# Performance work log

Measured on AMD Instinct MI355X. Metric: run time of the kernel, lower is better.

Reference implementation:

```python
"""Hybrid bidirectional encoder layer (macaron SwiGLU + parallel gated token mixers), applied to two request batches with the same weights.

Inputs:
  x_prompt (BATCH, SEQ, D_MODEL), x_sample (DEC_BATCH, DEC_SEQ, D_MODEL), and per-layer weights with a leading DEPTH axis.
Outputs:
  (y_prompt (BATCH, SEQ, D_MODEL), y_sample (DEC_BATCH, DEC_SEQ, D_MODEL))

Layer (sandwich RMSNorm around every sub-layer):
  x += 1/2 * post(SwiGLU_1(pre(x)))
  x += post(W_out[ sig(g_A) * (A(pre(x)) W_A) + sig(g_B) * (B(pre(x)) W_B) ])
  x += 1/2 * post(SwiGLU_2(pre(x)))
  A: LongNet-style dilated sliding-window attention, 3 head groups (window, dilation) in
     {(128,1),(512,4),(2048,16)}, keys gathered by stride on both sides, group outputs mixed by
     their softmax denominators; partial rotary (theta 5e5) on the first quarter of head dims.
  B: 2-D neighbourhood attention on a (ROWS, 64) token grid, min(8,ROWS) x 16 clamped window,
     learned per-head 2-D relative position bias.
"""
import jax, jax.numpy as jnp
from jax import lax

D_MODEL = 1024
BATCH = 2
SEQ = 8192
DEPTH = 1
DEC_BATCH = 2
DEC_SEQ = 16384

HEAD_DIM = 64
DILATED_PAIRS = ((128, 1), (512, 4), (2048, 16))
A_HEADS_PER_GROUP = 4
A_GROUPS = len(DILATED_PAIRS)
A_HEADS = A_HEADS_PER_GROUP * A_GROUPS
A_OUT = A_HEADS_PER_GROUP * HEAD_DIM
B_HEADS = 8
A_WIDTH = A_HEADS * HEAD_DIM
B_WIDTH = B_HEADS * HEAD_DIM
GATE_WIDTH = 2 * D_MODEL
IN_WIDTH = 3 * A_WIDTH + 3 * B_WIDTH + GATE_WIDTH
GRID_W = 64
NA_ROWS = 8
NA_COLS = 16
ROPE_THETA = 500000.0
ROT_DIM = HEAD_DIM // 4
D_FF = 2816
RMS_EPS = 1e-6
NEG = -1e30


def rms_norm(x, g):
    xf = x.astype(jnp.float32)
    y = xf * lax.rsqrt(jnp.mean(xf * xf, axis=-1, keepdims=True) + RMS_EPS)
    return (y * g.astype(jnp.float32)).astype(x.dtype)


def swiglu(h, w_gate, w_up, w_down):
    return (jax.nn.silu(h @ w_gate) * (h @ w_up)) @ w_down


def partial_rotary(x):
    S = x.shape[1]
    half = ROT_DIM // 2
    inv_freq = ROPE_THETA ** (-jnp.arange(0, ROT_DIM, 2, dtype=jnp.float32) / ROT_DIM)
    ang = jnp.arange(S, dtype=jnp.float32)[:, None] * inv_freq[None, :]
    cos = jnp.cos(ang)[None, :, None, :]
    sin = jnp.sin(ang)[None, :, None, :]
    xr = x[..., :ROT_DIM].astype(jnp.float32)
    x1, x2 = xr[..., :half], xr[..., half:]
    rot = jnp.concatenate([x1 * cos - x2 * sin, x2 * cos + x1 * sin], axis=-1).astype(x.dtype)
    return jnp.concatenate([rot, x[..., ROT_DIM:]], axis=-1)


def dilated_window_group(q, k, v, window, dilation):
    """Bidirectional dilated sliding window: query t attends to t + dilation*j, |j| <= R,
    R = window // (2*dilation). Residue classes t = m*dilation + r form subsequences where
    this is a banded window of radius R, swept in blocks of R queries over 3R gathered keys.
    q,k,v: (B, S, H, E). Returns output (B, S, H, E) and log-denominator (B, S, H)."""
    B, S, H, E = q.shape
    R = window // (2 * dilation)
    L = S // dilation
    nb = -(-L // R)
    Lp = nb * R

    def to_sub(x):
        return x.reshape(B, L, dilation, H, E).transpose(0, 2, 1, 3, 4)

    qb = jnp.pad(to_sub(q), ((0, 0), (0, 0), (0, Lp - L), (0, 0), (0, 0)))
    qb = qb.reshape(B, dilation, nb, R, H, E)

    def windows(x):
        xp = jnp.pad(to_sub(x), ((0, 0), (0, 0), (R, Lp - L + R), (0, 0), (0, 0)))
        xb = xp.reshape(B, dilation, nb + 2, R, H, E)
        return jnp.concatenate([xb[:, :, :-2], xb[:, :, 1:-1], xb[:, :, 2:]], axis=3)

    kw = windows(k)
    vw = windows(v)
    s = jnp.einsum('bdnqhe,bdnkhe->bdnhqk', qb, kw).astype(jnp.float32) * (E ** -0.5)
    qpos = (jnp.arange(nb) * R)[:, None] + jnp.arange(R)[None, :]
    kpos = (jnp.arange(nb) * R - R)[:, None] + jnp.arange(3 * R)[None, :]
    valid = (jnp.abs(kpos[:, None, :] - qpos[:, :, None]) <= R) \
        & (kpos >= 0)[:, None, :] & (kpos < L)[:, None, :]
    s = jnp.where(valid[None, None, :, None], s, NEG)
    lse = jax.nn.logsumexp(s, axis=-1)
    p = jnp.exp(s - lse[..., None])
    o = jnp.einsum('bdnhqk,bdnkhe->bdnqhe', p.astype(v.dtype), vw)
    o = o.reshape(B, dilation, Lp, H, E)[:, :, :L]
    o = o.transpose(0, 2, 1, 3, 4).reshape(B, S, H, E)
    lse = lse.transpose(0, 1, 2, 4, 3).reshape(B, dilation, Lp, H)[:, :, :L]
    lse = lse.transpose(0, 2, 1, 3).reshape(B, S, H)
    return o, lse


def neighbourhood_attention(q, k, v, rpb):
    """2-D neighbourhood attention on the (ROWS, GRID_W) grid. q,k,v: (B, S, H, E);
    rpb: (H, 2*NA_ROWS-1, 2*NA_COLS-1). Each grid row of queries gathers its kh key rows."""
    B, S, H, E = q.shape
    rows = S // GRID_W
    kh = min(NA_ROWS, rows)
    qg = q.reshape(B, rows, GRID_W, H, E)
    kg = k.reshape(B, rows, GRID_W, H, E)
    vg = v.reshape(B, rows, GRID_W, H, E)
    ri = jnp.arange(rows)
    rs = jnp.clip(ri - kh // 2, 0, rows - kh)
    row_idx = rs[:, None] + jnp.arange(kh)[None, :]
    k_rows = kg[:, row_idx]
    v_rows = vg[:, row_idx]
    cj = jnp.arange(GRID_W)
    cs = jnp.clip(cj - NA_COLS // 2, 0, GRID_W - NA_COLS)
    col_valid = (cj[None, :] >= cs[:, None]) & (cj[None, :] < cs[:, None] + NA_COLS)
    dr_idx = row_idx - ri[:, None] + (NA_ROWS - 1)
    dc_idx = jnp.clip(cj[None, :] - cj[:, None] + (NA_COLS - 1), 0, 2 * NA_COLS - 2)
    bias = rpb[:, dr_idx[:, None, :, None], dc_idx[None, :, None, :]]
    bias = bias.transpose(1, 0, 2, 3, 4).astype(jnp.float32)
    s = jnp.einsum('brqhe,brakhe->brhqak', qg, k_rows).astype(jnp.float32) * (E ** -0.5)
    s = jnp.where(col_valid[:, None, :], s + bias[None], NEG)
    p = jax.nn.softmax(s.reshape(B, rows, H, GRID_W, kh * GRID_W), axis=-1)
    p = p.reshape(B, rows, H, GRID_W, kh, GRID_W).astype(v.dtype)
    o = jnp.einsum('brhqak,brakhe->brqhe', p, v_rows)
    return o.reshape(B, S, H, E)


def token_mixer(h, w_in, b_gate, rpb, w_branch_a, w_branch_b, w_out):
    B, S, _ = h.shape
    proj = h @ w_in
    o0 = 0
    qa = proj[..., o0:o0 + A_WIDTH].reshape(B, S, A_HEADS, HEAD_DIM); o0 += A_WIDTH
    ka = proj[..., o0:o0 + A_WIDTH].reshape(B, S, A_HEADS, HEAD_DIM); o0 += A_WIDTH
    va = proj[..., o0:o0 + A_WIDTH].reshape(B, S, A_HEADS, HEAD_DIM); o0 += A_WIDTH
    qb = proj[..., o0:o0 + B_WIDTH].reshape(B, S, B_HEADS, HEAD_DIM); o0 += B_WIDTH
    kb = proj[..., o0:o0 + B_WIDTH].reshape(B, S, B_HEADS, HEAD_DIM); o0 += B_WIDTH
    vb = proj[..., o0:o0 + B_WIDTH].reshape(B, S, B_HEADS, HEAD_DIM); o0 += B_WIDTH
    g = proj[..., o0:o0 + GATE_WIDTH] + b_gate

    qa = partial_rotary(qa)
    ka = partial_rotary(ka)
    outs, lses = [], []
    for gi, (window, dilation) in enumerate(DILATED_PAIRS):
        sl = slice(gi * A_HEADS_PER_GROUP, (gi + 1) * A_HEADS_PER_GROUP)
        o, lse = dilated_window_group(qa[:, :, sl], ka[:, :, sl], va[:, :, sl], window, dilation)
        outs.append(o)
        lses.append(lse)
    alpha = jax.nn.softmax(jnp.stack(lses, axis=0), axis=0)
    oa = jnp.sum(alpha[..., None] * jnp.stack(outs, axis=0).astype(jnp.float32), axis=0)
    ya = oa.astype(h.dtype).reshape(B, S, A_OUT) @ w_branch_a

    ob = neighbourhood_attention(qb, kb, vb, rpb)
    yb = ob.reshape(B, S, B_WIDTH) @ w_branch_b

    gates = jax.nn.sigmoid(g.astype(jnp.float32)).astype(h.dtype)
    ga, gb = gates[..., :D_MODEL], gates[..., D_MODEL:]
    return (ga * ya + gb * yb) @ w_out


def encoder_stack(x, ffn1_pre_g, ffn1_post_g, ffn1_w_gate, ffn1_w_up, ffn1_w_down,
                  mix_pre_g, mix_post_g, w_in, b_gate, rpb, w_branch_a, w_branch_b, w_out,
                  ffn2_pre_g, ffn2_post_g, ffn2_w_gate, ffn2_w_up, ffn2_w_down):
    for l in range(DEPTH):
        h = rms_norm(x, ffn1_pre_g[l])
        x = x + 0.5 * rms_norm(swiglu(h, ffn1_w_gate[l], ffn1_w_up[l], ffn1_w_down[l]), ffn1_post_g[l])
        h = rms_norm(x, mix_pre_g[l])
        m = token_mixer(h, w_in[l], b_gate[l], rpb[l], w_branch_a[l], w_branch_b[l], w_out[l])
        x = x + rms_norm(m, mix_post_g[l])
        h = rms_norm(x, ffn2_pre_g[l])
        x = x + 0.5 * rms_norm(swiglu(h, ffn2_w_gate[l], ffn2_w_up[l], ffn2_w_down[l]), ffn2_post_g[l])
    return x


def setup_inputs(seed: int = 0) -> dict:
    key = jax.random.key(seed)
    ks = jax.random.split(key, 20)
    f32 = jnp.float32

    def nrm(k, shape, scale):
        return jax.random.normal(k, shape, f32) * scale

    def gain(k):
        return 1.0 + 0.1 * jax.random.normal(k, (DEPTH, D_MODEL), f32)

    return {
        "x_prompt": jax.random.normal(ks[0], (BATCH, SEQ, D_MODEL), f32),
        "x_sample": jax.random.normal(ks[1], (DEC_BATCH, DEC_SEQ, D_MODEL), f32),
        "ffn1_pre_g": gain(ks[2]),
        "ffn1_post_g": gain(ks[3]),
        "ffn1_w_gate": nrm(ks[4], (DEPTH, D_MODEL, D_FF), D_MODEL ** -0.5),
        "ffn1_w_up": nrm(ks[5], (DEPTH, D_MODEL, D_FF), D_MODEL ** -0.5),
        "ffn1_w_down": nrm(ks[6], (DEPTH, D_FF, D_MODEL), D_FF ** -0.5),
        "mix_pre_g": gain(ks[7]),
        "mix_post_g": gain(ks[8]),
        "w_in": nrm(ks[9], (DEPTH, D_MODEL, IN_WIDTH), D_MODEL ** -0.5),
        "b_gate": nrm(ks[10], (DEPTH, GATE_WIDTH), 0.1),
        "rpb": nrm(ks[11], (DEPTH, B_HEADS, 2 * NA_ROWS - 1, 2 * NA_COLS - 1), 0.5),
        "w_branch_a": nrm(ks[12], (DEPTH, A_OUT, D_MODEL), A_OUT ** -0.5),
        "w_branch_b": nrm(ks[13], (DEPTH, B_WIDTH, D_MODEL), B_WIDTH ** -0.5),
        "w_out": nrm(ks[14], (DEPTH, D_MODEL, D_MODEL), D_MODEL ** -0.5),
        "ffn2_pre_g": gain(ks[15]),
        "ffn2_post_g": gain(ks[16]),
        "ffn2_w_gate": nrm(ks[17], (DEPTH, D_MODEL, D_FF), D_MODEL ** -0.5),
        "ffn2_w_up": nrm(ks[18], (DEPTH, D_MODEL, D_FF), D_MODEL ** -0.5),
        "ffn2_w_down": nrm(ks[19], (DEPTH, D_FF, D_MODEL), D_FF ** -0.5),
    }


def reference(x_prompt, x_sample, ffn1_pre_g, ffn1_post_g, ffn1_w_gate, ffn1_w_up, ffn1_w_down,
              mix_pre_g, mix_post_g, w_in, b_gate, rpb, w_branch_a, w_branch_b, w_out,
              ffn2_pre_g, ffn2_post_g, ffn2_w_gate, ffn2_w_up, ffn2_w_down):
    y_prompt = encoder_stack(x_prompt, ffn1_pre_g, ffn1_post_g, ffn1_w_gate, ffn1_w_up, ffn1_w_down,
                             mix_pre_g, mix_post_g, w_in, b_gate, rpb, w_branch_a, w_branch_b, w_out,
                             ffn2_pre_g, ffn2_post_g, ffn2_w_gate, ffn2_w_up, ffn2_w_down)
    y_sample = encoder_stack(x_sample, ffn1_pre_g, ffn1_post_g, ffn1_w_gate, ffn1_w_up, ffn1_w_down,
                             mix_pre_g, mix_post_g, w_in, b_gate, rpb, w_branch_a, w_branch_b, w_out,
                             ffn2_pre_g, ffn2_post_g, ffn2_w_gate, ffn2_w_up, ffn2_w_down)
    return (y_prompt, y_sample)
```

## Files before the change

kernel.hip:

```cpp
#include <hip/hip_runtime.h>
#include <hip/hip_cooperative_groups.h>
#include <cstdio>
#include <cstdint>
namespace cg = cooperative_groups;

#define LAS __attribute__((address_space(3)))
typedef unsigned short bf16_t;
typedef short bf16x8 __attribute__((ext_vector_type(8)));
typedef short s16x4 __attribute__((ext_vector_type(4)));
typedef float f32x4 __attribute__((ext_vector_type(4)));
typedef float f32x16 __attribute__((ext_vector_type(16)));
typedef unsigned u32x4 __attribute__((ext_vector_type(4)));
typedef unsigned u32x2 __attribute__((ext_vector_type(2)));

constexpr int DM = 1024, FF = 2816, TALL = 49152, TP = 16384, TC = 16384, NCH = 3;
constexpr int INW = 5888, GOFF = 3840;
constexpr int NWAVES = 8, NTHR = 512;
constexpr float RMS_EPS = 1e-6f;
constexpr float LOG2E = 1.4426950408889634f;
constexpr float QSCALE = 0.125f * LOG2E;
constexpr float NEGBIG = -1e30f;

constexpr size_t MiB = 1u << 20;
constexpr size_t WS_WGU1 = 0, WS_WD1 = 11 * MiB, WS_WIN = 16 * MiB + MiB / 2, WS_WA = 28 * MiB, WS_WB = 28 * MiB + MiB / 2, WS_WOUT = 29 * MiB + MiB / 2,
                 WS_WGU2 = 31 * MiB + MiB / 2, WS_WD2 = 42 * MiB + MiB / 2, WS_ROPE = 48 * MiB, WS_LSE = 49 * MiB;
constexpr size_t WS_H = 50 * MiB;
constexpr size_t WS_A1 = 146 * MiB;
constexpr size_t WS_D = WS_H;
constexpr size_t WS_XB = 410 * MiB;
constexpr size_t WS_BAR = 506 * MiB;
constexpr size_t WS_END = 507 * MiB;
constexpr size_t WS_PROJ = 146 * MiB;
constexpr size_t WS_OG = 330 * MiB;
constexpr size_t WS_OA = 354 * MiB;
constexpr size_t WS_OB = 362 * MiB;
constexpr size_t WS_Z = 378 * MiB;

#ifndef STOP_AFTER
#define STOP_AFTER 99
#endif
#ifndef SKIP_A
#define SKIP_A 0
#endif
#ifndef SKIP_B
#define SKIP_B 0
#endif
constexpr int LDS_BYTES = 131072 + 16384;

typedef float f32x2_t __attribute__((ext_vector_type(2))); typedef __bf16 bf16x2_t __attribute__((ext_vector_type(2)));
__device__ __forceinline__ unsigned cvt_pk_bf16(float lo, float hi) { f32x2_t v = {lo, hi}; bf16x2_t b = __builtin_convertvector(v, bf16x2_t); return __builtin_bit_cast(unsigned, b); }
__device__ __forceinline__ float bf_lo(unsigned u) { return __uint_as_float(u << 16); }
__device__ __forceinline__ float bf_hi(unsigned u) { return __uint_as_float(u & 0xffff0000u); }
__device__ __forceinline__ float fexp2(float x) { return __builtin_amdgcn_exp2f(x); }
__device__ __forceinline__ float frcp(float x) { return __builtin_amdgcn_rcpf(x); }
__device__ __forceinline__ float sigmoidf_(float x) { return frcp(1.0f + fexp2(-x * LOG2E)); }
__device__ __forceinline__ float wave_sum(float v) {
#pragma unroll
    for (int o = 1; o < 64; o <<= 1) v += __shfl_xor(v, o);
    return v;
}

namespace pg8 {
constexpr int BM = 256, BK = 64, HALF = 128, HTB = HALF * BK * 2, STAGE_BYTES = 8 * HTB, NXCD = 8, WGM = 8;
__host__ __device__ __forceinline__ int lds_byte(int r, int c) { const int st = (r >> 4) * 2 + (c >> 5), rr = r & 15, cc = c & 31, ob = rr * 64 + cc * 2; return st * 1024 + (ob ^ (((ob >> 9) & 1) << 5)); }
__host__ __device__ __forceinline__ void stage_rc(int b, int& R, int& C) { const int st = b / 1024, sb = b % 1024, swz = sb ^ (((sb >> 9) & 1) << 5); R = (st >> 1) * 16 + swz / 64; C = (st & 1) * 32 + (swz % 64) / 2; }
__host__ __device__ __forceinline__ int perm32(int rho) { const int n = rho >> 4, i = rho & 15; return 8 * (i >> 2) + 4 * n + (i & 3); }

struct Unit { int pm, pn; };
struct Gemm { const bf16_t* A; const bf16_t* Bt; int M, N, K; };

struct StaticOrder {
    int nM, nN, nwg, G, c;
    __device__ void init(int M, int N, int G_, int c_) { nM = M / BM; nN = N / BM; nwg = nM * nN; G = G_; c = c_; }
    __device__ bool next(int i, Unit& u) const {
        const long L = (long)i * G + c; if (L >= nwg) return false;
        int wgid = (int)L; { const int q = nwg / NXCD, r = nwg % NXCD, xcd = wgid % NXCD, off = wgid / NXCD; wgid = (xcd < r ? xcd * (q + 1) : r * (q + 1) + (xcd - r) * q) + off; }
        const int nig = WGM * nN, gid = wgid / nig, fm = gid * WGM, gsz = (nM - fm) < WGM ? (nM - fm) : WGM;
        u.pm = fm + ((wgid % nig) % gsz); u.pn = (wgid % nig) / gsz; return true;
    }
};

template <class Epi>
__device__ __forceinline__ void gemm_phase(LAS unsigned char* lds, const Gemm g, const StaticOrder& S, const Epi& E) {
    int tid_ = threadIdx.x; asm volatile("" : "+v"(tid_));
    const int tid = tid_, wid = __builtin_amdgcn_readfirstlane(tid >> 6), lane = tid & 63, wr = wid >> 2, wc = wid & 3, fr = lane & 15, fq = lane >> 4;
    const int K = g.K, nt = K / BK;
    unsigned voffA[2], voffB[2];
#pragma unroll
    for (int i = 0; i < 2; ++i) { int R, C; stage_rc(tid * 16 + i * 8192, R, C); const int Rb = (R & ~31) + perm32(R & 31);
        voffA[i] = (unsigned)(R * K + C) * 2u; voffB[i] = (unsigned)(Rb * K + C) * 2u; }
    const size_t kstep = (size_t)(BK * 2);
    const size_t hstep = (size_t)HALF * K * 2;
    const size_t tstep = 2 * hstep;
    const unsigned ldsw = (unsigned)wid * 1024u;
    const int aoff = lds_byte(wr * 64 + fr, fq * 8), boff = lds_byte(wc * 32 + fr, fq * 8);
#define PG8_SA(b, h) (((b) * 2 + (h)) * HTB)
#define PG8_SB(b, h) ((4 + (b) * 2 + (h)) * HTB)
#define PG8_STAGE(bufoff, gbase, voff) do { _Pragma("unroll") for (int _i = 0; _i < 2; ++_i) \
        __builtin_amdgcn_global_load_lds((const __attribute__((address_space(1))) unsigned*)((const char*)(gbase) + (voff)[_i]), (LAS unsigned*)(lds + (bufoff) + ldsw + _i * 8192), 16, 0, 0); } while (0)
#define PG8_LDA(dst, b, h) do { _Pragma("unroll") for (int m = 0; m < 4; ++m) _Pragma("unroll") for (int k = 0; k < 2; ++k) dst[m][k] = *(const LAS bf16x8*)(lds + PG8_SA(b, h) + aoff + m * 2048 + k * 1024); } while (0)
#define PG8_LDB(dst, b, h) do { _Pragma("unroll") for (int n = 0; n < 2; ++n) _Pragma("unroll") for (int k = 0; k < 2; ++k) dst[n][k] = *(const LAS bf16x8*)(lds + PG8_SB(b, h) + boff + n * 2048 + k * 1024); } while (0)
#define PG8_MMA(ai, bj, At, Bt) do { __builtin_amdgcn_s_setprio(1); _Pragma("unroll") for (int m = 0; m < 4; ++m) _Pragma("unroll") for (int n = 0; n < 2; ++n) _Pragma("unroll") for (int k = 0; k < 2; ++k) \
        acc[ai][bj][m][n] = __builtin_amdgcn_mfma_f32_16x16x32_bf16(Bt[n][k], At[m][k], acc[ai][bj][m][n], 0, 0, 0); __builtin_amdgcn_s_setprio(0); } while (0)
#define PG8_WAIT_V(n) asm volatile("s_waitcnt vmcnt(" #n ")" ::: "memory")
#define PG8_WAIT_L(n) asm volatile("s_waitcnt lgkmcnt(" #n ")" ::: "memory")
#define PG8_BAR __builtin_amdgcn_s_barrier()
#define PG8_SCHED __builtin_amdgcn_sched_barrier(0)
    Unit cur, nxt; int ui = 0;
    if (!S.next(0, cur)) return;
    f32x4 acc[2][2][4][2];
#pragma unroll
    for (int a = 0; a < 2; ++a)
#pragma unroll
        for (int b = 0; b < 2; ++b)
#pragma unroll
            for (int m = 0; m < 4; ++m)
#pragma unroll
                for (int n = 0; n < 2; ++n) acc[a][b][m][n] = (f32x4){0.f, 0.f, 0.f, 0.f};
    bf16x8 At[4][2], B0[2][2], B1[2][2];
    const char* cA = (const char*)g.A + (size_t)cur.pm * tstep; const char* cB = (const char*)g.Bt + (size_t)cur.pn * tstep;
    PG8_STAGE(PG8_SB(0, 0), cB, voffB); PG8_STAGE(PG8_SB(0, 1), cB + hstep, voffB); PG8_STAGE(PG8_SA(0, 0), cA, voffA); PG8_STAGE(PG8_SA(0, 1), cA + hstep, voffA);
    if (wr == 1) PG8_BAR;
    PG8_WAIT_V(2); PG8_BAR;
    PG8_STAGE(PG8_SB(1, 0), cB + kstep, voffB); PG8_STAGE(PG8_SA(1, 0), cA + kstep, voffA); PG8_STAGE(PG8_SB(1, 1), cB + hstep + kstep, voffB);
    PG8_WAIT_V(6); PG8_BAR;
    for (;;) {
        const bool has_next = S.next(ui + 1, nxt);
        const char* nA = has_next ? (const char*)g.A + (size_t)nxt.pm * tstep : cA; const char* nB = has_next ? (const char*)g.Bt + (size_t)nxt.pn * tstep : cB;
#pragma nounroll
        for (int t = 0; t < nt; t += 2) {
            const bool last = (t == nt - 2);
            const char* a1 = cA + (size_t)(t + 1) * kstep;
            const char* a2 = last ? nA : cA + (size_t)(t + 2) * kstep; const char* b2 = last ? nB : cB + (size_t)(t + 2) * kstep;
            const char* a3 = a2 + kstep; const char* b3 = b2 + kstep;
            PG8_LDB(B0, 0, 0); PG8_LDB(B1, 0, 1); PG8_SCHED; PG8_LDA(At, 0, 0); PG8_STAGE(PG8_SA(1, 1), a1 + hstep, voffA);
            PG8_WAIT_V(8); PG8_WAIT_L(0); PG8_BAR; PG8_MMA(0, 0, At, B0); PG8_MMA(0, 1, At, B1); PG8_BAR; PG8_SCHED;
            PG8_LDA(At, 0, 1); PG8_STAGE(PG8_SB(0, 0), b2, voffB); PG8_STAGE(PG8_SB(0, 1), b2 + hstep, voffB); PG8_STAGE(PG8_SA(0, 0), a2, voffA);
            PG8_WAIT_V(8); PG8_WAIT_L(0); PG8_BAR; PG8_MMA(1, 0, At, B0); PG8_MMA(1, 1, At, B1); PG8_BAR; PG8_SCHED;
            PG8_LDB(B0, 1, 0); PG8_LDB(B1, 1, 1); PG8_SCHED; PG8_LDA(At, 1, 0); PG8_STAGE(PG8_SA(0, 1), a2 + hstep, voffA);
            PG8_WAIT_V(8); PG8_WAIT_L(0); PG8_BAR; PG8_MMA(0, 0, At, B0); PG8_MMA(0, 1, At, B1); PG8_BAR; PG8_SCHED;
            PG8_LDA(At, 1, 1); PG8_STAGE(PG8_SB(1, 0), b3, voffB); PG8_STAGE(PG8_SB(1, 1), b3 + hstep, voffB); PG8_STAGE(PG8_SA(1, 0), a3, voffA);
            PG8_WAIT_V(8); PG8_WAIT_L(0); PG8_BAR; PG8_MMA(1, 0, At, B0); PG8_MMA(1, 1, At, B1); PG8_BAR; PG8_SCHED;
        }
        if (wr == 0) PG8_BAR;
        E(acc, cur, wr, wc, fr, fq);
        if (!has_next) break;
#pragma unroll
        for (int a = 0; a < 2; ++a)
#pragma unroll
            for (int b = 0; b < 2; ++b)
#pragma unroll
                for (int m = 0; m < 4; ++m)
#pragma unroll
                    for (int n = 0; n < 2; ++n) acc[a][b][m][n] = (f32x4){0.f, 0.f, 0.f, 0.f};
        cur = nxt; cA = nA; cB = nB; ++ui;
        if (wr == 1) PG8_BAR;
    }
    PG8_WAIT_V(0);
    PG8_BAR;
#undef PG8_SA
#undef PG8_SB
#undef PG8_STAGE
#undef PG8_LDA
#undef PG8_LDB
#undef PG8_MMA
#undef PG8_WAIT_V
#undef PG8_WAIT_L
#undef PG8_BAR
#undef PG8_SCHED
}
}
using pg8::Unit;

typedef f32x4 AccT[2][2][4][2];

#define OPAQUE(o) asm volatile("" : "+v"(o))
struct EpiPlain {
    bf16_t* O; int ldc;
    __device__ __forceinline__ void operator()(const AccT& acc, const Unit& u, int wr, int wc, int fr, int fq) const {
        const unsigned lo = (unsigned)((u.pm * 256 + wr * 64 + fr) * ldc + u.pn * 256 + wc * 32 + 8 * fq) * 2u;
#pragma unroll
        for (int ai = 0; ai < 2; ++ai)
#pragma unroll
            for (int m = 0; m < 4; ++m) { unsigned o = lo + (unsigned)((ai * 128 + m * 16) * ldc) * 2u; OPAQUE(o); char* rowp = (char*)O + o;
#pragma unroll
                for (int bj = 0; bj < 2; ++bj) { const f32x4 v0 = acc[ai][bj][m][0], v1 = acc[ai][bj][m][1];
                    u32x4 w; w.x = cvt_pk_bf16(v0[0], v0[1]); w.y = cvt_pk_bf16(v0[2], v0[3]); w.z = cvt_pk_bf16(v1[0], v1[1]); w.w = cvt_pk_bf16(v1[2], v1[3]);
                    *(u32x4*)(rowp + bj * 256) = w; } }
    }
};
struct EpiSwiglu {
    bf16_t* O;
    __device__ __forceinline__ void operator()(const AccT& acc, const Unit& u, int wr, int wc, int fr, int fq) const {
        const unsigned lo = (unsigned)((u.pm * 256 + wr * 64 + fr) * FF + u.pn * 128 + wc * 32 + 8 * fq) * 2u;
#pragma unroll
        for (int ai = 0; ai < 2; ++ai)
#pragma unroll
            for (int m = 0; m < 4; ++m) { unsigned o = lo + (unsigned)((ai * 128 + m * 16) * FF) * 2u; OPAQUE(o); char* rowp = (char*)O + o;
                float r[8];
#pragma unroll
                for (int n = 0; n < 2; ++n)
#pragma unroll
                    for (int j = 0; j < 4; ++j) { const float gt = acc[ai][0][m][n][j], up = acc[ai][1][m][n][j]; r[n * 4 + j] = gt * sigmoidf_(gt) * up; }
                u32x4 w; w.x = cvt_pk_bf16(r[0], r[1]); w.y = cvt_pk_bf16(r[2], r[3]); w.z = cvt_pk_bf16(r[4], r[5]); w.w = cvt_pk_bf16(r[6], r[7]);
                *(u32x4*)rowp = w; }
    }
};
struct EpiProj {
    bf16_t* O; const float* rope; const float* bgate; int posmask;
    __device__ __forceinline__ void operator()(const AccT& acc, const Unit& u, int wr, int wc, int fr, int fq) const {
        const int pn = u.pn;
        const int row0 = u.pm * 256 + wr * 64 + fr, col0 = pn * 256 + wc * 32 + 8 * fq;
        const unsigned lo = (unsigned)(row0 * INW + col0) * 2u;
        const bool ropeTile = pn < 6, gateTile = pn >= 15;
        const float sc = (pn < 3 || pn == 9 || pn == 10) ? QSCALE : 1.0f;
        const bool rot = ropeTile && ((wc & 1) == 0) && (fq < 2);
        if (gateTile) {
#pragma unroll
            for (int bj = 0; bj < 2; ++bj) { const f32x4 b0 = *(const f32x4*)(bgate + col0 - GOFF + bj * 128), b1 = *(const f32x4*)(bgate + col0 - GOFF + bj * 128 + 4);
#pragma unroll
                for (int ai = 0; ai < 2; ++ai)
#pragma unroll
                    for (int m = 0; m < 4; ++m) { unsigned o = lo + (unsigned)((ai * 128 + m * 16) * INW) * 2u + bj * 256; OPAQUE(o);
                        f32x4 v0 = acc[ai][bj][m][0] + b0, v1 = acc[ai][bj][m][1] + b1;
#pragma unroll
                        for (int j = 0; j < 4; ++j) { v0[j] = sigmoidf_(v0[j]); v1[j] = sigmoidf_(v1[j]); }
                        u32x4 w; w.x = cvt_pk_bf16(v0[0], v0[1]); w.y = cvt_pk_bf16(v0[2], v0[3]); w.z = cvt_pk_bf16(v1[0], v1[1]); w.w = cvt_pk_bf16(v1[2], v1[3]);
                        *(u32x4*)((char*)O + o) = w; } }
        } else {
#pragma unroll
            for (int ai = 0; ai < 2; ++ai)
#pragma unroll
                for (int m = 0; m < 4; ++m) { unsigned o = lo + (unsigned)((ai * 128 + m * 16) * INW) * 2u; OPAQUE(o);
                    f32x4 cs = (f32x4){1.f, 1.f, 1.f, 1.f}, sn = (f32x4){0.f, 0.f, 0.f, 0.f};
                    if (rot) { unsigned ro = (unsigned)(((row0 + ai * 128 + m * 16) & posmask) * 16 + 4 * fq) * 4u; OPAQUE(ro); cs = *(const f32x4*)((const char*)rope + ro); sn = *(const f32x4*)((const char*)rope + ro + 32); }
#pragma unroll
                    for (int bj = 0; bj < 2; ++bj) { f32x4 v0 = acc[ai][bj][m][0], v1 = acc[ai][bj][m][1];
                        if (ropeTile) { const f32x4 x1 = v0, x2 = v1; v0 = x1 * cs - x2 * sn; v1 = x2 * cs + x1 * sn; }
                        v0 = v0 * sc; v1 = v1 * sc;
                        u32x4 w; w.x = cvt_pk_bf16(v0[0], v0[1]); w.y = cvt_pk_bf16(v0[2], v0[3]); w.z = cvt_pk_bf16(v1[0], v1[1]); w.w = cvt_pk_bf16(v1[2], v1[3]);
                        *(u32x4*)((char*)O + o + bj * 256) = w; }
                    asm volatile("" ::: "memory"); }
        }
    }
};
template <bool ADD> struct EpiGate {
    bf16_t* Z; const bf16_t* P; int goff;
    __device__ __forceinline__ void operator()(const AccT& acc, const Unit& u, int wr, int wc, int fr, int fq) const {
        const int row0 = u.pm * 256 + wr * 64 + fr, col0 = u.pn * 256 + wc * 32 + 8 * fq;
        const unsigned zl = (unsigned)(row0 * DM + col0) * 2u, gl = (unsigned)(row0 * INW + goff + col0) * 2u;
#pragma unroll
        for (int ai = 0; ai < 2; ++ai)
#pragma unroll
            for (int m = 0; m < 4; ++m) {
                unsigned zo_ = zl + (unsigned)((ai * 128 + m * 16) * DM) * 2u, go_ = gl + (unsigned)((ai * 128 + m * 16) * INW) * 2u; OPAQUE(zo_); OPAQUE(go_);
                char* zp = (char*)Z + zo_; const char* gp = (const char*)P + go_;
#pragma unroll
                for (int bj = 0; bj < 2; ++bj) { const f32x4 v0 = acc[ai][bj][m][0], v1 = acc[ai][bj][m][1];
                    const u32x4 gw = *(const u32x4*)(gp + bj * 256);
                    float r[8];
                    r[0] = bf_lo(gw.x) * v0[0]; r[1] = bf_hi(gw.x) * v0[1]; r[2] = bf_lo(gw.y) * v0[2]; r[3] = bf_hi(gw.y) * v0[3];
                    r[4] = bf_lo(gw.z) * v1[0]; r[5] = bf_hi(gw.z) * v1[1]; r[6] = bf_lo(gw.w) * v1[2]; r[7] = bf_hi(gw.w) * v1[3];
                    if (ADD) { const u32x4 zo = *(const u32x4*)(zp + bj * 256);
                        r[0] += bf_lo(zo.x); r[1] += bf_hi(zo.x); r[2] += bf_lo(zo.y); r[3] += bf_hi(zo.y); r[4] += bf_lo(zo.z); r[5] += bf_hi(zo.z); r[6] += bf_lo(zo.w); r[7] += bf_hi(zo.w); }
                    u32x4 w; w.x = cvt_pk_bf16(r[0], r[1]); w.y = cvt_pk_bf16(r[2], r[3]); w.z = cvt_pk_bf16(r[4], r[5]); w.w = cvt_pk_bf16(r[6], r[7]);
                    *(u32x4*)(zp + bj * 256) = w; }
                asm volatile("" ::: "memory"); }
    }
};

struct Args {
    const float* in[20];
    float* out;
    unsigned char* ws;
};

__device__ __forceinline__ void transpose_item(const float* W, int ldw, int sc, bf16_t* WT, int K, int n0, int k0, LAS float* scr, int lane) {
#pragma unroll 8
    for (int i = 0; i < 32; ++i) { const int kk = 2 * i + (lane >> 5); scr[kk * 33 + (lane & 31)] = W[(size_t)(k0 + kk) * ldw + sc]; }
    asm volatile("s_waitcnt lgkmcnt(0)" ::: "memory");
    const int c = lane & 7;
#pragma unroll
    for (int j = 0; j < 4; ++j) { const int n = (lane >> 3) + 8 * j; const LAS float* s = scr + (8 * c) * 33 + n;
        u32x4 o; o.x = cvt_pk_bf16(s[0 * 33], s[1 * 33]); o.y = cvt_pk_bf16(s[2 * 33], s[3 * 33]); o.z = cvt_pk_bf16(s[4 * 33], s[5 * 33]); o.w = cvt_pk_bf16(s[6 * 33], s[7 * 33]);
        *(u32x4*)(WT + (size_t)(n0 + n) * K + k0 + 8 * c) = o; }
    asm volatile("s_waitcnt lgkmcnt(0)" ::: "memory");
}
template <int KIND>
__device__ __forceinline__ void transpose_items(const float* W0, const float* W1, int ldw, bf16_t* WT, int K, int N, LAS float* scr, int lane, int gw, int NGW) {
    const int nblk = N / 32, nitems = (K / 64) * nblk;
    for (int it = gw; it < nitems; it += NGW) {
        const int kb = it / nblk, nb = it % nblk, n0 = nb * 32, n = n0 + (lane & 31);
        const float* W = W0; int sc = n;
        if (KIND == 1) { const int tile = n >> 8, bj = (n >> 7) & 1, j = n & 127; W = bj ? W1 : W0; sc = tile * 128 + j; }
        if (KIND == 2) { if (n < 1536 && (n & 63) < 16) { const int p = n & 15; const int d = (p < 8) ? ((p & 3) + ((p >> 2) << 3)) : (4 + (p & 3) + (((p - 8) >> 2) << 3)); sc = (n & ~15) + d; } }
        transpose_item(W, ldw, sc, WT, K, n0, kb * 64, scr, lane);
    }
}

template <bool HAS_D, bool HAS_H, bool XIN16, bool XOUT16>
__device__ __forceinline__ void row_pass(const float* xa, const float* xb, const bf16_t* x16in, const bf16_t* D, const float* gpost, float dscale, float* xout, bf16_t* x16out, const float* gpre, bf16_t* hout, int lane, int gw, int NGW) {
    f32x4 gp[4], gq[4];
#pragma unroll
    for (int j = 0; j < 4; ++j) { if (HAS_D) gp[j] = *(const f32x4*)(gpost + 4 * lane + 256 * j); if (HAS_H) gq[j] = *(const f32x4*)(gpre + 4 * lane + 256 * j); }
    for (int row = gw; row < TALL; row += NGW) {
        f32x4 v[4];
        if (XIN16) {
#pragma unroll
            for (int j = 0; j < 4; ++j) { const u32x2 w = *(const u32x2*)(x16in + (size_t)row * DM + 4 * lane + 256 * j); v[j] = (f32x4){bf_lo(w.x), bf_hi(w.x), bf_lo(w.y), bf_hi(w.y)}; }
        } else {
            const float* xr = (row < TP) ? xa + (size_t)row * DM : xb + (size_t)(row - TP) * DM;
#pragma unroll
            for (int j = 0; j < 4; ++j) v[j] = *(const f32x4*)(xr + 4 * lane + 256 * j);
        }
        if (HAS_D) {
            f32x4 d[4]; float ss = 0.f;
#pragma unroll
            for (int j = 0; j < 4; ++j) { const u32x2 w = *(const u32x2*)(D + (size_t)row * DM + 4 * lane + 256 * j);
                d[j] = (f32x4){bf_lo(w.x), bf_hi(w.x), bf_lo(w.y), bf_hi(w.y)}; ss += (d[j][0] * d[j][0] + d[j][1] * d[j][1]) + (d[j][2] * d[j][2] + d[j][3] * d[j][3]); }
            const float r = dscale * __builtin_amdgcn_rsqf(wave_sum(ss) * (1.0f / DM) + RMS_EPS);
#pragma unroll
            for (int j = 0; j < 4; ++j) { v[j] = v[j] + d[j] * gp[j] * r;
                if (XOUT16) { u32x2 w; w.x = cvt_pk_bf16(v[j][0], v[j][1]); w.y = cvt_pk_bf16(v[j][2], v[j][3]); *(u32x2*)(x16out + (size_t)row * DM + 4 * lane + 256 * j) = w; }
                else *(f32x4*)(xout + (size_t)row * DM + 4 * lane + 256 * j) = v[j]; }
        }
        if (HAS_H) {
            float ss = 0.f;
#pragma unroll
            for (int j = 0; j < 4; ++j) ss += (v[j][0] * v[j][0] + v[j][1] * v[j][1]) + (v[j][2] * v[j][2] + v[j][3] * v[j][3]);
            const float r = __builtin_amdgcn_rsqf(wave_sum(ss) * (1.0f / DM) + RMS_EPS);
#pragma unroll
            for (int j = 0; j < 4; ++j) { const f32x4 o = v[j] * gq[j] * r; u32x2 w; w.x = cvt_pk_bf16(o[0], o[1]); w.y = cvt_pk_bf16(o[2], o[3]);
                *(u32x2*)(hout + (size_t)row * DM + 4 * lane + 256 * j) = w; }
        }
    }
}

constexpr int KS = 144;
constexpr int WAVE_LDS = 2 * 32 * KS;
constexpr int RPB_OFF = 81920;
__device__ __forceinline__ int crow(int r, int hi) { return (r & 3) + 8 * (r >> 2) + 4 * hi; }
__device__ __forceinline__ s16x4 vtr(LAS const unsigned char* p) { return __builtin_bit_cast(s16x4, __builtin_amdgcn_ds_read_tr16_b64_v4i16((LAS s16x4*)p)); }

struct KVRegs { u32x4 k[4], v[4]; };

#define ATT_LOAD(R, tokexpr) do { _Pragma("unroll") for (int _i = 0; _i < 4; ++_i) { const int _rowi = (lane >> 3) + 8 * _i; const size_t _tok = (size_t)(tokexpr); \
        const bf16_t* _p = proj + _tok * INW + 8 * (lane & 7); R.k[_i] = *(const u32x4*)(_p + kcol); R.v[_i] = *(const u32x4*)(_p + vcol); } } while (0)
#define ATT_STORE(R) do { _Pragma("unroll") for (int _i = 0; _i < 4; ++_i) { const int _rowi = (lane >> 3) + 8 * _i; \
        *(LAS u32x4*)(wl + _rowi * KS + 16 * (lane & 7)) = R.k[_i]; *(LAS u32x4*)(wl + 32 * KS + _rowi * KS + 16 * (lane & 7)) = R.v[_i]; } } while (0)
#define ATT_QK(s) do { s = (f32x16){0.f,0.f,0.f,0.f,0.f,0.f,0.f,0.f,0.f,0.f,0.f,0.f,0.f,0.f,0.f,0.f}; _Pragma("unroll") for (int _d = 0; _d < 4; ++_d) { \
        const bf16x8 _kf = *(const LAS bf16x8*)(wl + q32 * KS + 32 * _d + 16 * hi); s = __builtin_amdgcn_mfma_f32_32x32x16_bf16(_kf, qr[_d], s, 0, 0, 0); } } while (0)
#define ATT_SOFTMAX_PV(s) do { \
        float _tm = s[0]; _Pragma("unroll") for (int _r = 1; _r < 16; ++_r) _tm = fmaxf(_tm, s[_r]); \
        _tm = fmaxf(_tm, __shfl_xor(_tm, 32)); \
        if (__any(_tm > m_run)) { const float _mn = fmaxf(m_run, _tm), _al = fexp2(m_run - _mn); m_run = _mn; l_run *= _al; \
            _Pragma("unroll") for (int _r = 0; _r < 16; ++_r) { oT0[_r] *= _al; oT1[_r] *= _al; } } \
        float _sum = 0.f; _Pragma("unroll") for (int _r = 0; _r < 16; ++_r) { s[_r] = fexp2(s[_r] - m_run); _sum += s[_r]; } \
        l_run += _sum; \
        u32x4 _p0, _p1; _p0.x = cvt_pk_bf16(s[0], s[1]); _p0.y = cvt_pk_bf16(s[2], s[3]); _p0.z = cvt_pk_bf16(s[4], s[5]); _p0.w = cvt_pk_bf16(s[6], s[7]); \
        _p1.x = cvt_pk_bf16(s[8], s[9]); _p1.y = cvt_pk_bf16(s[10], s[11]); _p1.z = cvt_pk_bf16(s[12], s[13]); _p1.w = cvt_pk_bf16(s[14], s[15]); \
        const bf16x8 _pb0 = __builtin_bit_cast(bf16x8, _p0), _pb1 = __builtin_bit_cast(bf16x8, _p1); \
        { const s16x4 a = vtr(vtb), b = vtr(vtb + 8 * KS); const bf16x8 vf = (bf16x8){a[0], a[1], a[2], a[3], b[0], b[1], b[2], b[3]}; oT0 = __builtin_amdgcn_mfma_f32_32x32x16_bf16(vf, _pb0, oT0, 0, 0, 0); } \
        { const s16x4 a = vtr(vtb + 16 * KS), b = vtr(vtb + 24 * KS); const bf16x8 vf = (bf16x8){a[0], a[1], a[2], a[3], b[0], b[1], b[2], b[3]}; oT0 = __builtin_amdgcn_mfma_f32_32x32x16_bf16(vf, _pb1, oT0, 0, 0, 0); } \
        { const s16x4 a = vtr(vtb + 64), b = vtr(vtb + 64 + 8 * KS); const bf16x8 vf = (bf16x8){a[0], a[1], a[2], a[3], b[0], b[1], b[2], b[3]}; oT1 = __builtin_amdgcn_mfma_f32_32x32x16_bf16(vf, _pb0, oT1, 0, 0, 0); } \
        { const s16x4 a = vtr(vtb + 64 + 16 * KS), b = vtr(vtb + 64 + 24 * KS); const bf16x8 vf = (bf16x8){a[0], a[1], a[2], a[3], b[0], b[1], b[2], b[3]}; oT1 = __builtin_amdgcn_mfma_f32_32x32x16_bf16(vf, _pb1, oT1, 0, 0, 0); } \
    } while (0)
#define ATT_WRITE_O(orow) do { \
        _Pragma("unroll") for (int _g = 0; _g < 4; ++_g) { \
            u32x2 w0, w1; w0.x = cvt_pk_bf16(oT0[4 * _g] * inv, oT0[4 * _g + 1] * inv); w0.y = cvt_pk_bf16(oT0[4 * _g + 2] * inv, oT0[4 * _g + 3] * inv); \
            w1.x = cvt_pk_bf16(oT1[4 * _g] * inv, oT1[4 * _g + 1] * inv); w1.y = cvt_pk_bf16(oT1[4 * _g + 2] * inv, oT1[4 * _g + 3] * inv); \
            *(u32x2*)((orow) + 8 * _g + 4 * hi) = w0; *(u32x2*)((orow) + 32 + 8 * _g + 4 * hi) = w1; } } while (0)

__device__ __forceinline__ void attnA_unit(int u, const bf16_t* proj, bf16_t* og, float* lse, int S, LAS unsigned char* wl, int lane) {
    const int q32 = lane & 31, hi = lane >> 5;
    const int g = u / 2048, rem = u % 2048, h = rem / 512, idx = rem % 512;
    const int per_seq = S / 32, seq = idx / per_seq, ii = idx % per_seq;
    const int dsh = 2 * g, dl = 1 << dsh;
    const int r = ii & (dl - 1), c = ii >> dsh, L = S >> dsh;
    const int hd = 4 * g + h, qcol = hd * 64, kcol = 768 + hd * 64, vcol = 1536 + hd * 64;
    const size_t seqbase = (size_t)seq * S;
    const int qm = 32 * c + q32;
    const size_t qtok = seqbase + (size_t)qm * dl + r;
    bf16x8 qr[4];
#pragma unroll
    for (int d = 0; d < 4; ++d) qr[d] = *(const bf16x8*)(proj + qtok * INW + qcol + 16 * d + 8 * hi);
    const int m0 = 32 * c - 64;
    LAS const unsigned char* vtb = wl + 32 * KS + (4 * hi + ((lane & 15) >> 2)) * KS + (16 * ((lane >> 4) & 1) + 4 * (lane & 3)) * 2;
    float m_run = -1e29f, l_run = 0.f;
    f32x16 oT0 = (f32x16){0.f,0.f,0.f,0.f,0.f,0.f,0.f,0.f,0.f,0.f,0.f,0.f,0.f,0.f,0.f,0.f}, oT1 = oT0;
    KVRegs Ra, Rb;
#define TOKA(t) (seqbase + (size_t)min(max(m0 + 32 * (t) + _rowi, 0), L - 1) * dl + r)
#define A_TILE(t) do { \
        f32x16 s; ATT_QK(s); \
        const int kb0 = m0 + 32 * (t); \
        if (kb0 < 0 || kb0 + 32 > L) { \
            _Pragma("unroll") for (int rr = 0; rr < 16; ++rr) { const int km = kb0 + crow(rr, hi); const int dk = km - qm; \
                const bool ok = (km >= 0) && (km < L) && (dk <= 64) && (dk >= -64); s[rr] = ok ? s[rr] : NEGBIG; } \
        } else if ((t) == 0) { \
            _Pragma("unroll") for (int rr = 0; rr < 16; ++rr) s[rr] = (crow(rr, hi) >= q32) ? s[rr] : NEGBIG; \
        } else if ((t) == 4) { \
            _Pragma("unroll") for (int rr = 0; rr < 16; ++rr) s[rr] = (crow(rr, hi) <= q32) ? s[rr] : NEGBIG; \
        } \
        ATT_SOFTMAX_PV(s); } while (0)
    ATT_LOAD(Ra, TOKA(0)); ATT_LOAD(Rb, TOKA(1));
    ATT_STORE(Ra); ATT_LOAD(Ra, TOKA(2)); A_TILE(0);
    ATT_STORE(Rb); ATT_LOAD(Rb, TOKA(3)); A_TILE(1);
    ATT_STORE(Ra); ATT_LOAD(Ra, TOKA(4)); A_TILE(2);
    ATT_STORE(Rb); A_TILE(3);
    ATT_STORE(Ra); A_TILE(4);
#undef A_TILE
#undef TOKA
    const float lt = l_run + __shfl_xor(l_run, 32);
    const float inv = frcp(lt);
    bf16_t* orow = og + qtok * 768 + hd * 64;
    ATT_WRITE_O(orow);
    if (hi == 0) lse[qtok * 12 + hd] = m_run + __builtin_amdgcn_logf(lt);
}

__device__ __forceinline__ void attnB_unit(int u, const bf16_t* proj, bf16_t* ob, int S, LAS unsigned char* wl, LAS const float* rpbL, int lane) {
    const int q32 = lane & 31, hi = lane >> 5;
    const int h = u / 512, idx = u % 512;
    const int per_seq = S / 32, seq = idx / per_seq, ii = idx % per_seq;
    const int rp = ii >> 2, cc = ii & 3, rows = S / 64;
    const int ri0 = 2 * rp, qrow = ri0 + (q32 >> 4), qcolg = 16 * cc + (q32 & 15);
    const int qcol = 2304 + h * 64, kcol = 2816 + h * 64, vcol = 3328 + h * 64;
    const size_t seqbase = (size_t)seq * S;
    const size_t qtok = seqbase + (size_t)qrow * 64 + qcolg;
    bf16x8 qr[4];
#pragma unroll
    for (int d = 0; d < 4; ++d) qr[d] = *(const bf16x8*)(proj + qtok * INW + qcol + 16 * d + 8 * hi);
    const int w0 = (cc == 0) ? 0 : (cc == 1) ? 8 : (cc == 2) ? 24 : 32;
    const int rs0 = min(max(ri0 - 4, 0), rows - 8), rs1 = min(max(ri0 - 3, 0), rows - 8);
    const int ntile = rs1 + 8 - rs0;
    const int rsq = min(max(qrow - 4, 0), rows - 8), csq = min(max(qcolg - 8, 0), 48);
    LAS const unsigned char* vtb = wl + 32 * KS + (4 * hi + ((lane & 15) >> 2)) * KS + (16 * ((lane >> 4) & 1) + 4 * (lane & 3)) * 2;
    LAS const float* rb = rpbL + h * 465;
    const unsigned vmaskh = (0xFFFFu << (csq - w0)) >> (4 * hi);
    float m_run = -1e29f, l_run = 0.f;
    f32x16 oT0 = (f32x16){0.f,0.f,0.f,0.f,0.f,0.f,0.f,0.f,0.f,0.f,0.f,0.f,0.f,0.f,0.f,0.f}, oT1 = oT0;
    KVRegs Ra, Rb;
#define TOKB(t) (seqbase + (size_t)(rs0 + (t)) * 64 + w0 + _rowi)
#define B_TILE(t) do { \
        f32x16 s; ATT_QK(s); \
        const int kr = rs0 + (t); \
        const bool rowok = (kr >= rsq) && (kr < rsq + 8); \
        LAS const float* rbt = rb + ((kr - qrow + 7) * 31 + (w0 - qcolg + 15) + 4 * hi); \
        const unsigned mh = rowok ? vmaskh : 0u; \
        float bv[16]; \
        _Pragma("unroll") for (int rr = 0; rr < 16; ++rr) bv[rr] = rbt[(rr & 3) + 8 * (rr >> 2)];     \
        _Pragma("unroll") for (int rr = 0; rr < 16; ++rr) { const int ko = (rr & 3) + 8 * (rr >> 2); \
            const float sb = s[rr] + bv[rr]; s[rr] = (mh & (1u << ko)) ? sb : NEGBIG; } \
        ATT_SOFTMAX_PV(s); } while (0)
    ATT_LOAD(Ra, TOKB(0)); ATT_LOAD(Rb, TOKB(1));
    ATT_STORE(Ra); ATT_LOAD(Ra, TOKB(2)); B_TILE(0);
    ATT_STORE(Rb); ATT_LOAD(Rb, TOKB(3)); B_TILE(1);
    ATT_STORE(Ra); ATT_LOAD(Ra, TOKB(4)); B_TILE(2);
    ATT_STORE(Rb); ATT_LOAD(Rb, TOKB(5)); B_TILE(3);
    ATT_STORE(Ra); ATT_LOAD(Ra, TOKB(6)); B_TILE(4);
    ATT_STORE(Rb); ATT_LOAD(Rb, TOKB(7)); B_TILE(5);
    ATT_STORE(Ra); if (ntile > 8) { ATT_LOAD(Ra, TOKB(8)); } B_TILE(6);
    ATT_STORE(Rb); B_TILE(7);
    if (ntile > 8) { ATT_STORE(Ra); B_TILE(8); }
#undef B_TILE
#undef TOKB
    const float lt = l_run + __shfl_xor(l_run, 32);
    const float inv = frcp(lt);
    bf16_t* orow = ob + qtok * 512 + h * 64;
    ATT_WRITE_O(orow);
}


#define XB_TMO      128
#define XB_XCNT(j)  (256  + 64 * (j))
#define XB_XSUB(j)  (1280 + 64 * (j))
#define XB_XGEN(j)  (2304 + 64 * (j))
#define XB_TOP      3328
#define XB_TOPGEN   3392
#define XCD_BAR_WORDS 3456
#define XB_SPIN_CAP (1u << 18)
__device__ __forceinline__ unsigned xb_ld(unsigned* p)              { return __hip_atomic_load(p, __ATOMIC_RELAXED, __HIP_MEMORY_SCOPE_AGENT); }
__device__ __forceinline__ unsigned xb_add(unsigned* p, unsigned v) { return __hip_atomic_fetch_add(p, v, __ATOMIC_RELAXED, __HIP_MEMORY_SCOPE_AGENT); }
__device__ __forceinline__ unsigned xb_xcc_id() { return (unsigned)__builtin_amdgcn_s_getreg((3 << 11) | 20) & 0xFu; }
#define XB_SPIN(cond, bar) do { unsigned _sp = 0; while (cond) { __builtin_amdgcn_s_sleep(1); \
    if ((++_sp & 255u) == 0u) { if (xb_ld(&(bar)[XB_TMO])) break; if (_sp > XB_SPIN_CAP) { atomicAdd(&(bar)[XB_TMO], 1u); break; } } } } while (0)
struct XcdBarrier { unsigned* bar; unsigned x; volatile LAS unsigned* st; };
__device__ __forceinline__ XcdBarrier xcd_barrier_post(unsigned* bar, volatile LAS unsigned* st) {
    XcdBarrier b; b.bar = bar; b.x = xb_xcc_id(); b.st = st;
    if (threadIdx.x == 0) (void)xb_add(&bar[XB_XCNT(b.x)], 1u);
    return b;
}
__device__ __forceinline__ void xcd_barrier_complete(unsigned* bar, unsigned x, unsigned& nloc, unsigned& nx) {
    const unsigned G = gridDim.x * gridDim.y * gridDim.z;
    unsigned sum, cnt, mine, sp = 0u;
    for (;;) {
        sum = 0u; cnt = 0u; mine = 0u;
#pragma unroll
        for (unsigned j = 0; j < 16; ++j) { const unsigned c = xb_ld(&bar[XB_XCNT(j)]); sum += c; cnt += (c > 0u) ? 1u : 0u; mine = (j == x) ? c : mine; }
        if (sum == G) break;
        __builtin_amdgcn_s_sleep(1);
        if ((++sp & 255u) == 0u) { if (xb_ld(&bar[XB_TMO])) break; if (sp > XB_SPIN_CAP) { atomicAdd(&bar[XB_TMO], 1u); break; } }
    }
    nloc = mine > 0u ? mine : 1u; nx = cnt > 0u ? cnt : 1u;
}
__device__ __forceinline__ void xcd_barrier(const XcdBarrier& b) {
    asm volatile("s_waitcnt vmcnt(0)" ::: "memory");
    __syncthreads();
    if (threadIdx.x == 0) {
        unsigned* bar = b.bar;
        __builtin_amdgcn_s_waitcnt(0);
        unsigned nloc = b.st[0], nx = b.st[1];
        if (nloc == 0u) { xcd_barrier_complete(bar, b.x, nloc, nx); b.st[0] = nloc; b.st[1] = nx; }
        const unsigned old = xb_add(&bar[XB_XSUB(b.x)], 1u);
        const unsigned gen = old / nloc;
        if (old + 1u == (gen + 1u) * nloc) {
            __builtin_amdgcn_fence(__ATOMIC_RELEASE, "agent");
            asm volatile("s_waitcnt vmcnt(0)" ::: "memory");
            const unsigned og = xb_add(&bar[XB_TOP], 1u);
            const unsigned tg = og / nx;
            if (og + 1u == (tg + 1u) * nx) xb_add(&bar[XB_TOPGEN], 1u);
            else XB_SPIN(xb_ld(&bar[XB_TOPGEN]) == tg, bar);
            __builtin_amdgcn_fence(__ATOMIC_ACQUIRE, "agent");
            xb_add(&bar[XB_XGEN(b.x)], 1u);
            asm volatile("s_waitcnt vmcnt(0)" ::: "memory");
        } else {
            XB_SPIN(xb_ld(&bar[XB_XGEN(b.x)]) == gen, bar);
            __builtin_amdgcn_fence(__ATOMIC_ACQUIRE, "agent");
            asm volatile("s_waitcnt vmcnt(0)" ::: "memory");
        }
    }
    __syncthreads();
}

#define CGSYNC() do { asm volatile("s_waitcnt vmcnt(0) lgkmcnt(0)" ::: "memory"); grid.sync(); __builtin_amdgcn_fence(__ATOMIC_ACQUIRE, "agent"); asm volatile("s_waitcnt vmcnt(0)" ::: "memory"); } while (0)
#define GSYNC() xcd_barrier(xbar)

template <int CH>
__device__ __forceinline__ void mixer_chunk(const XcdBarrier& xbar, LAS unsigned char* lds, int G, int gw, int NGW, const bf16_t* H, const bf16_t* Win, const bf16_t* Wa, const bf16_t* Wb, const bf16_t* Wout,
        bf16_t* proj, bf16_t* og, float* lse, bf16_t* oa, bf16_t* ob, bf16_t* Z, bf16_t* Dbuf, const float* rope, const float* bgate, const float* rpb) {
    int tid_ = threadIdx.x; asm volatile("" : "+v"(tid_));
    const int tid = tid_, lane = tid & 63, wid = __builtin_amdgcn_readfirstlane(tid >> 6);
    pg8::StaticOrder SO;
    const int gwx = ((G % 8 == 0) ? ((int)(blockIdx.x % 8) * (G / 8) + (int)(blockIdx.x / 8)) : (int)blockIdx.x) * NWAVES + wid;

        constexpr int ch = CH; constexpr int S = (CH == 0) ? 8192 : 16384;
        const bf16_t* Hc = H + (size_t)ch * TC * DM;
        { pg8::Gemm g{Hc, Win, TC, INW, DM}; SO.init(TC, INW, G, blockIdx.x); EpiProj E{proj, rope, bgate, S - 1}; pg8::gemm_phase(lds, g, SO, E); }
        GSYNC();
        {
            LAS unsigned char* wl = lds + wid * WAVE_LDS;
            for (int u = gwx; u < 3 * 4 * (TC / 32); u += NGW) { if (!SKIP_A) attnA_unit(u, proj, og, lse, S, wl, lane); }
        }
        GSYNC();
        {
            LAS float* rpbL = (LAS float*)(lds + RPB_OFF);
            for (int i = tid; i < 8 * 465; i += NTHR) rpbL[i] = rpb[i] * LOG2E;
            __syncthreads();
            LAS unsigned char* wl = lds + wid * WAVE_LDS;
            for (int u = gwx; u < 8 * (TC / 32); u += NGW) { if (!SKIP_B) attnB_unit(u, proj, ob, S, wl, rpbL, lane); }
            for (int i = blockIdx.x * NTHR + tid; i < TC * 32; i += G * NTHR) {
                const int tl = i >> 5, h = (i >> 3) & 3, c8 = i & 7;
                const float l0 = lse[tl * 12 + h], l1 = lse[tl * 12 + 4 + h], l2 = lse[tl * 12 + 8 + h];
                const float mx = fmaxf(l0, fmaxf(l1, l2));
                float e0 = fexp2(l0 - mx), e1 = fexp2(l1 - mx), e2 = fexp2(l2 - mx);
                const float is = frcp(e0 + e1 + e2); e0 *= is; e1 *= is; e2 *= is;
                const bf16_t* p = og + (size_t)tl * 768 + h * 64 + c8 * 8;
                const u32x4 v0 = *(const u32x4*)p, v1 = *(const u32x4*)(p + 256), v2 = *(const u32x4*)(p + 512);
                u32x4 w;
                w.x = cvt_pk_bf16(e0 * bf_lo(v0.x) + e1 * bf_lo(v1.x) + e2 * bf_lo(v2.x), e0 * bf_hi(v0.x) + e1 * bf_hi(v1.x) + e2 * bf_hi(v2.x));
                w.y = cvt_pk_bf16(e0 * bf_lo(v0.y) + e1 * bf_lo(v1.y) + e2 * bf_lo(v2.y), e0 * bf_hi(v0.y) + e1 * bf_hi(v1.y) + e2 * bf_hi(v2.y));
                w.z = cvt_pk_bf16(e0 * bf_lo(v0.z) + e1 * bf_lo(v1.z) + e2 * bf_lo(v2.z), e0 * bf_hi(v0.z) + e1 * bf_hi(v1.z) + e2 * bf_hi(v2.z));
                w.w = cvt_pk_bf16(e0 * bf_lo(v0.w) + e1 * bf_lo(v1.w) + e2 * bf_lo(v2.w), e0 * bf_hi(v0.w) + e1 * bf_hi(v1.w) + e2 * bf_hi(v2.w));
                *(u32x4*)(oa + (size_t)tl * 256 + h * 64 + c8 * 8) = w;
            }
        }
        GSYNC();
        { pg8::Gemm g{oa, Wa, TC, DM, 256}; SO.init(TC, DM, G, blockIdx.x); EpiGate<false> E{Z, proj, GOFF}; pg8::gemm_phase(lds, g, SO, E); }
        { pg8::Gemm g{ob, Wb, TC, DM, 512}; SO.init(TC, DM, G, blockIdx.x); EpiGate<true> E{Z, proj, GOFF + DM}; pg8::gemm_phase(lds, g, SO, E); }
        GSYNC();
        { pg8::Gemm g{Z, Wout, TC, DM, DM}; SO.init(TC, DM, G, blockIdx.x); EpiPlain E{Dbuf + (size_t)ch * TC * DM, DM}; pg8::gemm_phase(lds, g, SO, E); }

}

__global__ void __launch_bounds__(NTHR, 2) enc_fwd(Args a) {
    extern __shared__ __attribute__((aligned(16))) unsigned char lds_raw[];
    LAS unsigned char* lds = (LAS unsigned char*)lds_raw;
    cg::grid_group grid = cg::this_grid();
    const int tid = threadIdx.x, lane = tid & 63, wid = __builtin_amdgcn_readfirstlane(tid >> 6);
    const int G = gridDim.x, gw = blockIdx.x * NWAVES + wid, NGW = G * NWAVES;
    unsigned char* ws = a.ws;
    const float* x_p = a.in[0]; const float* x_s = a.in[1];
    bf16_t* Wgu1 = (bf16_t*)(ws + WS_WGU1); bf16_t* Wd1 = (bf16_t*)(ws + WS_WD1); bf16_t* Win = (bf16_t*)(ws + WS_WIN);
    bf16_t* Wa = (bf16_t*)(ws + WS_WA); bf16_t* Wb = (bf16_t*)(ws + WS_WB); bf16_t* Wout = (bf16_t*)(ws + WS_WOUT);
    bf16_t* Wgu2 = (bf16_t*)(ws + WS_WGU2); bf16_t* Wd2 = (bf16_t*)(ws + WS_WD2);
    float* rope = (float*)(ws + WS_ROPE); float* lse = (float*)(ws + WS_LSE);
    bf16_t* H = (bf16_t*)(ws + WS_H); bf16_t* A1 = (bf16_t*)(ws + WS_A1); bf16_t* Dbuf = (bf16_t*)(ws + WS_D); bf16_t* XB = (bf16_t*)(ws + WS_XB);
    bf16_t* proj = (bf16_t*)(ws + WS_PROJ); bf16_t* og = (bf16_t*)(ws + WS_OG); bf16_t* oa = (bf16_t*)(ws + WS_OA); bf16_t* ob = (bf16_t*)(ws + WS_OB); bf16_t* Z = (bf16_t*)(ws + WS_Z);
    float* out = a.out;
    volatile LAS unsigned* xst = (volatile LAS unsigned*)(lds + 131072 + 8192);
    if (tid < 2) xst[tid] = 0u;
    __syncthreads();
    const XcdBarrier xbar = xcd_barrier_post((unsigned*)(ws + WS_BAR), xst);

    {
        LAS float* scr = (LAS float*)(lds + wid * 16384);
        transpose_items<1>(a.in[4], a.in[5], FF, Wgu1, DM, 2 * FF, scr, lane, gw, NGW);
        transpose_items<0>(a.in[6], nullptr, DM, Wd1, FF, DM, scr, lane, gw, NGW);
        transpose_items<2>(a.in[9], nullptr, INW, Win, DM, INW, scr, lane, gw, NGW);
        transpose_items<0>(a.in[12], nullptr, DM, Wa, 256, DM, scr, lane, gw, NGW);
        transpose_items<0>(a.in[13], nullptr, DM, Wb, 512, DM, scr, lane, gw, NGW);
        transpose_items<0>(a.in[14], nullptr, DM, Wout, DM, DM, scr, lane, gw, NGW);
        transpose_items<1>(a.in[17], a.in[18], FF, Wgu2, DM, 2 * FF, scr, lane, gw, NGW);
        transpose_items<0>(a.in[19], nullptr, DM, Wd2, FF, DM, scr, lane, gw, NGW);
        for (int i = blockIdx.x * NTHR + tid; i < 16384 * 8; i += G * NTHR) {
            const int pos = i >> 3, f = i & 7;
            const double invf = (f == 0) ? 1.0 : (f == 1) ? 0.19392274474868576 : (f == 2) ? 0.03760603093086393 : (f == 3) ? 0.007292664737217109 : (f == 4) ? 0.001414213562373095
                              : (f == 5) ? 0.0002742481756762073 : (f == 6) ? 5.318295896944988e-05 : 1.031338537721246e-05;
            const float angf = (float)pos * (float)invf;
            double tt = (double)angf * 0.15915494309189535; tt -= floor(tt);
            const float fr = (float)tt;
            rope[pos * 16 + f] = __builtin_amdgcn_cosf(fr); rope[pos * 16 + 8 + f] = __builtin_amdgcn_sinf(fr);
        }
        row_pass<false, true, false, false>(x_p, x_s, nullptr, nullptr, nullptr, 0.f, nullptr, nullptr, a.in[2], H, lane, gw, NGW);
    }
    CGSYNC();
    pg8::StaticOrder SO;
    { pg8::Gemm g{H, Wgu1, TALL, 2 * FF, DM}; SO.init(TALL, 2 * FF, G, blockIdx.x); EpiSwiglu E{A1}; pg8::gemm_phase(lds, g, SO, E); }
    GSYNC();
    { pg8::Gemm g{A1, Wd1, TALL, DM, FF}; SO.init(TALL, DM, G, blockIdx.x); EpiPlain E{Dbuf, DM}; pg8::gemm_phase(lds, g, SO, E); }
    GSYNC();
    row_pass<true, true, false, true>(x_p, x_s, nullptr, Dbuf, a.in[3], 0.5f, nullptr, XB, a.in[7], H, lane, gw, NGW);
    GSYNC();
    if (STOP_AFTER <= 1) return;
    if (STOP_AFTER <= 1) return;
    mixer_chunk<0>(xbar, lds, G, gw, NGW, H, Win, Wa, Wb, Wout, proj, og, lse, oa, ob, Z, Dbuf, rope, a.in[10], a.in[11]);
    mixer_chunk<1>(xbar, lds, G, gw, NGW, H, Win, Wa, Wb, Wout, proj, og, lse, oa, ob, Z, Dbuf, rope, a.in[10], a.in[11]);
    mixer_chunk<2>(xbar, lds, G, gw, NGW, H, Win, Wa, Wb, Wout, proj, og, lse, oa, ob, Z, Dbuf, rope, a.in[10], a.in[11]);
    GSYNC();
    row_pass<true, true, true, true>(nullptr, nullptr, XB, Dbuf, a.in[8], 1.0f, nullptr, XB, a.in[15], H, lane, gw, NGW);
    GSYNC();
    if (STOP_AFTER <= 2) return;
    if (STOP_AFTER <= 2) return;
    { pg8::Gemm g{H, Wgu2, TALL, 2 * FF, DM}; SO.init(TALL, 2 * FF, G, blockIdx.x); EpiSwiglu E{A1}; pg8::gemm_phase(lds, g, SO, E); }
    GSYNC();
    { pg8::Gemm g{A1, Wd2, TALL, DM, FF}; SO.init(TALL, DM, G, blockIdx.x); EpiPlain E{Dbuf, DM}; pg8::gemm_phase(lds, g, SO, E); }
    GSYNC();
    row_pass<true, false, true, false>(nullptr, nullptr, XB, Dbuf, a.in[16], 0.5f, out, nullptr, nullptr, nullptr, lane, gw, NGW);
}

extern "C" void kernel_launch(void* const* d_in, const int* in_sizes, int n_in, void* d_out, int out_size, void* d_ws, size_t ws_size, hipStream_t stream) {
    static int grid = 0;
    if (grid == 0) {
        if (n_in != 20 || out_size != TALL * DM || ws_size < WS_END) { fprintf(stderr, "kernel_launch: unexpected shapes (n_in %d out %d ws %zu)\n", n_in, out_size, ws_size); grid = -1; return; }
        int dev = 0, cus = 0, per_cu = 0;
        hipGetDevice(&dev);
        hipDeviceGetAttribute(&cus, hipDeviceAttributeMultiprocessorCount, dev);
        hipFuncSetAttribute((const void*)enc_fwd, hipFuncAttributeMaxDynamicSharedMemorySize, LDS_BYTES);
        hipOccupancyMaxActiveBlocksPerMultiprocessor(&per_cu, (const void*)enc_fwd, NTHR, LDS_BYTES);
        if (per_cu < 1) per_cu = 1;
        grid = cus * per_cu;
        (void)hipGetLastError();
    }
    if (grid < 0) return;
    if (hipMemsetAsync((char*)d_ws + WS_BAR, 0, 16384, stream) != hipSuccess) { fprintf(stderr, "memset of barrier words failed\n"); return; }
    Args a{};
    for (int i = 0; i < 20; ++i) a.in[i] = (const float*)d_in[i];
    a.out = (float*)d_out; a.ws = (unsigned char*)d_ws;
    void* args[] = {&a};
    hipError_t e = hipLaunchCooperativeKernel((const void*)enc_fwd, dim3(grid), dim3(NTHR), args, LDS_BYTES, stream);
    if (e != hipSuccess) fprintf(stderr, "cooperative launch failed: %s (grid %d)\n", hipGetErrorString(e), grid);
}
```

Before: 2.850 ms.

## Store projections head-major with dilation-permuted positions and pair attention tiles

The input projection epilogue now writes Q/K/V in a head-major layout. For dilated groups, token positions are permuted so that each dilation residue's keys are contiguous, and gate outputs go to a separate pitched region. Attention kernels read K/V as contiguous 64-wide rows into an XOR-swizzled, double-slot LDS buffer and process two key tiles per softmax step. The gate epilogue batches its loads, the weight transpose prefetches into registers, and an extra grid sync is added at startup. Together these aim to cut strided gathers and LDS bank conflicts in attention, at the cost of more scattered epilogue stores and more register pressure.

```diff
diff --git a/kernel.hip b/kernel.hip
--- a/kernel.hip
+++ b/kernel.hip
@@ -15,6 +15,8 @@
 
 constexpr int DM = 1024, FF = 2816, TALL = 49152, TP = 16384, TC = 16384, NCH = 3;
 constexpr int INW = 5888, GOFF = 3840;
+constexpr int HSL = TC * 64;
+constexpr int GPITCH = 2048;
 constexpr int NWAVES = 8, NTHR = 512;
 constexpr float RMS_EPS = 1e-6f;
 constexpr float LOG2E = 1.4426950408889634f;
@@ -207,64 +209,85 @@
     }
 };
 struct EpiProj {
-    bf16_t* O; const float* rope; const float* bgate; int posmask;
+    bf16_t* O; const float* rope; const float* bgate; int posmask; int lgS;
     __device__ __forceinline__ void operator()(const AccT& acc, const Unit& u, int wr, int wc, int fr, int fq) const {
         const int pn = u.pn;
         const int row0 = u.pm * 256 + wr * 64 + fr, col0 = pn * 256 + wc * 32 + 8 * fq;
-        const unsigned lo = (unsigned)(row0 * INW + col0) * 2u;
         const bool ropeTile = pn < 6, gateTile = pn >= 15;
         const float sc = (pn < 3 || pn == 9 || pn == 10) ? QSCALE : 1.0f;
         const bool rot = ropeTile && ((wc & 1) == 0) && (fq < 2);
         if (gateTile) {
+            const unsigned lo = (unsigned)(3840 * TC + row0 * GPITCH + (col0 - GOFF)) * 2u;
 #pragma unroll
             for (int bj = 0; bj < 2; ++bj) { const f32x4 b0 = *(const f32x4*)(bgate + col0 - GOFF + bj * 128), b1 = *(const f32x4*)(bgate + col0 - GOFF + bj * 128 + 4);
 #pragma unroll
                 for (int ai = 0; ai < 2; ++ai)
 #pragma unroll
-                    for (int m = 0; m < 4; ++m) { unsigned o = lo + (unsigned)((ai * 128 + m * 16) * INW) * 2u + bj * 256; OPAQUE(o);
+                    for (int m = 0; m < 4; ++m) { unsigned o = lo + (unsigned)((ai * 128 + m * 16) * GPITCH) * 2u + bj * 256; OPAQUE(o);
                         f32x4 v0 = acc[ai][bj][m][0] + b0, v1 = acc[ai][bj][m][1] + b1;
 #pragma unroll
                         for (int j = 0; j < 4; ++j) { v0[j] = sigmoidf_(v0[j]); v1[j] = sigmoidf_(v1[j]); }
                         u32x4 w; w.x = cvt_pk_bf16(v0[0], v0[1]); w.y = cvt_pk_bf16(v0[2], v0[3]); w.z = cvt_pk_bf16(v1[0], v1[1]); w.w = cvt_pk_bf16(v1[2], v1[3]);
                         *(u32x4*)((char*)O + o) = w; } }
         } else {
-#pragma unroll
-            for (int ai = 0; ai < 2; ++ai)
-#pragma unroll
-                for (int m = 0; m < 4; ++m) { unsigned o = lo + (unsigned)((ai * 128 + m * 16) * INW) * 2u; OPAQUE(o);
-                    f32x4 cs = (f32x4){1.f, 1.f, 1.f, 1.f}, sn = (f32x4){0.f, 0.f, 0.f, 0.f};
-                    if (rot) { unsigned ro = (unsigned)(((row0 + ai * 128 + m * 16) & posmask) * 16 + 4 * fq) * 4u; OPAQUE(ro); cs = *(const f32x4*)((const char*)rope + ro); sn = *(const f32x4*)((const char*)rope + ro + 32); }
+            const int dsh = (pn < 9) ? 2 * (pn % 3) : 0;
+            const int hs0 = pn * 4 + (wc >> 1);
+            const unsigned hoff = (unsigned)(hs0 * HSL + 32 * (wc & 1) + 8 * fq) * 2u;
+#pragma unroll
+            for (int ai = 0; ai < 2; ++ai) {
+                f32x4 csv[4], snv[4];
+#pragma unroll
+                for (int m = 0; m < 4; ++m) { csv[m] = (f32x4){1.f, 1.f, 1.f, 1.f}; snv[m] = (f32x4){0.f, 0.f, 0.f, 0.f}; }
+                if (ropeTile) {
+#pragma unroll
+                    for (int m = 0; m < 4; ++m) { unsigned ro = (unsigned)(((row0 + ai * 128 + m * 16) & posmask) * 16 + 4 * (fq & 1)) * 4u; OPAQUE(ro);
+                        const f32x4 c = *(const f32x4*)((const char*)rope + ro), s = *(const f32x4*)((const char*)rope + ro + 32);
+                        csv[m] = rot ? c : csv[m]; snv[m] = rot ? s : snv[m]; }
+                }
+#pragma unroll
+                for (int m = 0; m < 4; ++m) { const int row = row0 + ai * 128 + m * 16, t = row & posmask;
+                    const int pos = (row - t) + ((t & ((1 << dsh) - 1)) << (lgS - dsh)) + (t >> dsh);
+                    unsigned o = hoff + (unsigned)pos * 128u; OPAQUE(o);
+                    const f32x4 cs = csv[m], sn = snv[m];
 #pragma unroll
                     for (int bj = 0; bj < 2; ++bj) { f32x4 v0 = acc[ai][bj][m][0], v1 = acc[ai][bj][m][1];
                         if (ropeTile) { const f32x4 x1 = v0, x2 = v1; v0 = x1 * cs - x2 * sn; v1 = x2 * cs + x1 * sn; }
                         v0 = v0 * sc; v1 = v1 * sc;
                         u32x4 w; w.x = cvt_pk_bf16(v0[0], v0[1]); w.y = cvt_pk_bf16(v0[2], v0[3]); w.z = cvt_pk_bf16(v1[0], v1[1]); w.w = cvt_pk_bf16(v1[2], v1[3]);
-                        *(u32x4*)((char*)O + o + bj * 256) = w; }
+                        *(u32x4*)((char*)O + o + (unsigned)(bj * 2 * HSL) * 2u) = w; }
                     asm volatile("" ::: "memory"); }
+            }
         }
     }
 };
 template <bool ADD> struct EpiGate {
     bf16_t* Z; const bf16_t* P; int goff;
     __device__ __forceinline__ void operator()(const AccT& acc, const Unit& u, int wr, int wc, int fr, int fq) const {
+        constexpr int RB = ADD ? 2 : 4;
         const int row0 = u.pm * 256 + wr * 64 + fr, col0 = u.pn * 256 + wc * 32 + 8 * fq;
-        const unsigned zl = (unsigned)(row0 * DM + col0) * 2u, gl = (unsigned)(row0 * INW + goff + col0) * 2u;
+        const unsigned zl = (unsigned)(row0 * DM + col0) * 2u, gl = (unsigned)(3840 * TC + row0 * GPITCH + goff + col0) * 2u;
 #pragma unroll
         for (int ai = 0; ai < 2; ++ai)
 #pragma unroll
-            for (int m = 0; m < 4; ++m) {
-                unsigned zo_ = zl + (unsigned)((ai * 128 + m * 16) * DM) * 2u, go_ = gl + (unsigned)((ai * 128 + m * 16) * INW) * 2u; OPAQUE(zo_); OPAQUE(go_);
-                char* zp = (char*)Z + zo_; const char* gp = (const char*)P + go_;
-#pragma unroll
-                for (int bj = 0; bj < 2; ++bj) { const f32x4 v0 = acc[ai][bj][m][0], v1 = acc[ai][bj][m][1];
-                    const u32x4 gw = *(const u32x4*)(gp + bj * 256);
-                    float r[8];
-                    r[0] = bf_lo(gw.x) * v0[0]; r[1] = bf_hi(gw.x) * v0[1]; r[2] = bf_lo(gw.y) * v0[2]; r[3] = bf_hi(gw.y) * v0[3];
-                    r[4] = bf_lo(gw.z) * v1[0]; r[5] = bf_hi(gw.z) * v1[1]; r[6] = bf_lo(gw.w) * v1[2]; r[7] = bf_hi(gw.w) * v1[3];
-                    if (ADD) { const u32x4 zo = *(const u32x4*)(zp + bj * 256);
-                        r[0] += bf_lo(zo.x); r[1] += bf_hi(zo.x); r[2] += bf_lo(zo.y); r[3] += bf_hi(zo.y); r[4] += bf_lo(zo.z); r[5] += bf_hi(zo.z); r[6] += bf_lo(zo.w); r[7] += bf_hi(zo.w); }
-                    u32x4 w; w.x = cvt_pk_bf16(r[0], r[1]); w.y = cvt_pk_bf16(r[2], r[3]); w.z = cvt_pk_bf16(r[4], r[5]); w.w = cvt_pk_bf16(r[6], r[7]);
-                    *(u32x4*)(zp + bj * 256) = w; }
+            for (int mb = 0; mb < 4; mb += RB) {
+                u32x4 gw[RB][2], zo[RB][2]; unsigned zoff[RB];
+#pragma unroll
+                for (int k = 0; k < RB; ++k) { const int m = mb + k;
+                    unsigned zo_ = zl + (unsigned)((ai * 128 + m * 16) * DM) * 2u, go_ = gl + (unsigned)((ai * 128 + m * 16) * GPITCH) * 2u; OPAQUE(zo_); OPAQUE(go_);
+                    zoff[k] = zo_;
+#pragma unroll
+                    for (int bj = 0; bj < 2; ++bj) { gw[k][bj] = *(const u32x4*)((const char*)P + go_ + bj * 256); if (ADD) zo[k][bj] = *(const u32x4*)((const char*)Z + zo_ + bj * 256); } }
+#pragma unroll
+                for (int k = 0; k < RB; ++k) { const int m = mb + k;
+#pragma unroll
+                    for (int bj = 0; bj < 2; ++bj) { const f32x4 v0 = acc[ai][bj][m][0], v1 = acc[ai][bj][m][1]; const u32x4 g = gw[k][bj];
+                        float r[8];
+                        r[0] = bf_lo(g.x) * v0[0]; r[1] = bf_hi(g.x) * v0[1]; r[2] = bf_lo(g.y) * v0[2]; r[3] = bf_hi(g.y) * v0[3];
+                        r[4] = bf_lo(g.z) * v1[0]; r[5] = bf_hi(g.z) * v1[1]; r[6] = bf_lo(g.w) * v1[2]; r[7] = bf_hi(g.w) * v1[3];
+                        if (ADD) { const u32x4 z = zo[k][bj];
+                            r[0] += bf_lo(z.x); r[1] += bf_hi(z.x); r[2] += bf_lo(z.y); r[3] += bf_hi(z.y); r[4] += bf_lo(z.z); r[5] += bf_hi(z.z); r[6] += bf_lo(z.w); r[7] += bf_hi(z.w); }
+                        u32x4 w; w.x = cvt_pk_bf16(r[0], r[1]); w.y = cvt_pk_bf16(r[2], r[3]); w.z = cvt_pk_bf16(r[4], r[5]); w.w = cvt_pk_bf16(r[6], r[7]);
+                        *(u32x4*)((char*)Z + zoff[k] + bj * 256) = w; } }
                 asm volatile("" ::: "memory"); }
     }
 };
@@ -276,8 +299,11 @@
 };
 
 __device__ __forceinline__ void transpose_item(const float* W, int ldw, int sc, bf16_t* WT, int K, int n0, int k0, LAS float* scr, int lane) {
-#pragma unroll 8
-    for (int i = 0; i < 32; ++i) { const int kk = 2 * i + (lane >> 5); scr[kk * 33 + (lane & 31)] = W[(size_t)(k0 + kk) * ldw + sc]; }
+    float tv[32];
+#pragma unroll
+    for (int i = 0; i < 32; ++i) tv[i] = W[(size_t)(k0 + 2 * i + (lane >> 5)) * ldw + sc];
+#pragma unroll
+    for (int i = 0; i < 32; ++i) scr[(2 * i + (lane >> 5)) * 33 + (lane & 31)] = tv[i];
     asm volatile("s_waitcnt lgkmcnt(0)" ::: "memory");
     const int c = lane & 7;
 #pragma unroll
@@ -336,63 +362,72 @@
     }
 }
 
-constexpr int KS = 144;
-constexpr int WAVE_LDS = 2 * 32 * KS;
-constexpr int RPB_OFF = 81920;
+constexpr int WAVE_LDS = 16384;
+constexpr int RPB_OFF = 131072;
 __device__ __forceinline__ int crow(int r, int hi) { return (r & 3) + 8 * (r >> 2) + 4 * hi; }
 __device__ __forceinline__ s16x4 vtr(LAS const unsigned char* p) { return __builtin_bit_cast(s16x4, __builtin_amdgcn_ds_read_tr16_b64_v4i16((LAS s16x4*)p)); }
 
 struct KVRegs { u32x4 k[4], v[4]; };
-
-#define ATT_LOAD(R, tokexpr) do { _Pragma("unroll") for (int _i = 0; _i < 4; ++_i) { const int _rowi = (lane >> 3) + 8 * _i; const size_t _tok = (size_t)(tokexpr); \
-        const bf16_t* _p = proj + _tok * INW + 8 * (lane & 7); R.k[_i] = *(const u32x4*)(_p + kcol); R.v[_i] = *(const u32x4*)(_p + vcol); } } while (0)
-#define ATT_STORE(R) do { _Pragma("unroll") for (int _i = 0; _i < 4; ++_i) { const int _rowi = (lane >> 3) + 8 * _i; \
-        *(LAS u32x4*)(wl + _rowi * KS + 16 * (lane & 7)) = R.k[_i]; *(LAS u32x4*)(wl + 32 * KS + _rowi * KS + 16 * (lane & 7)) = R.v[_i]; } } while (0)
-#define ATT_QK(s) do { s = (f32x16){0.f,0.f,0.f,0.f,0.f,0.f,0.f,0.f,0.f,0.f,0.f,0.f,0.f,0.f,0.f,0.f}; _Pragma("unroll") for (int _d = 0; _d < 4; ++_d) { \
-        const bf16x8 _kf = *(const LAS bf16x8*)(wl + q32 * KS + 32 * _d + 16 * hi); s = __builtin_amdgcn_mfma_f32_32x32x16_bf16(_kf, qr[_d], s, 0, 0, 0); } } while (0)
-#define ATT_SOFTMAX_PV(s) do { \
-        float _tm = s[0]; _Pragma("unroll") for (int _r = 1; _r < 16; ++_r) _tm = fmaxf(_tm, s[_r]); \
+#define F16Z (f32x16){0.f,0.f,0.f,0.f,0.f,0.f,0.f,0.f,0.f,0.f,0.f,0.f,0.f,0.f,0.f,0.f}
+
+#define ATT_LOAD(R, posexpr) do { _Pragma("unroll") for (int _i = 0; _i < 4; ++_i) { const int _rowi = (lane >> 3) + 8 * _i; const size_t _off = (size_t)(posexpr) * 64 + 8 * (lane & 7); \
+        R.k[_i] = *(const u32x4*)(kbase + _off); R.v[_i] = *(const u32x4*)(vbase + _off); } } while (0)
+#define ATT_STORE(R, slot) do { _Pragma("unroll") for (int _i = 0; _i < 4; ++_i) { \
+        *(LAS u32x4*)(wl + (slot) * 8192 + wst + _i * 1024) = R.k[_i]; *(LAS u32x4*)(wl + (slot) * 8192 + 4096 + wst + _i * 1024) = R.v[_i]; } } while (0)
+#define ATT_QK(s, slot) do { s = F16Z; _Pragma("unroll") for (int _d = 0; _d < 4; ++_d) { \
+        const bf16x8 _kf = *(const LAS bf16x8*)(wl + (slot) * 8192 + q32 * 128 + ((kx ^ (2 * _d)) << 4)); s = __builtin_amdgcn_mfma_f32_32x32x16_bf16(_kf, qr[_d], s, 0, 0, 0); } } while (0)
+#define ATT_PACK(p0, p1, s) do { u32x4 _a, _b; _a.x = cvt_pk_bf16(s[0], s[1]); _a.y = cvt_pk_bf16(s[2], s[3]); _a.z = cvt_pk_bf16(s[4], s[5]); _a.w = cvt_pk_bf16(s[6], s[7]); \
+        _b.x = cvt_pk_bf16(s[8], s[9]); _b.y = cvt_pk_bf16(s[10], s[11]); _b.z = cvt_pk_bf16(s[12], s[13]); _b.w = cvt_pk_bf16(s[14], s[15]); \
+        p0 = __builtin_bit_cast(bf16x8, _a); p1 = __builtin_bit_cast(bf16x8, _b); } while (0)
+#define ATT_PV(slot, p0, p1) do { LAS const unsigned char* _v0 = wl + (slot) * 8192 + 4096 + vb0; LAS const unsigned char* _v1 = wl + (slot) * 8192 + 4096 + (vb0 ^ 64); \
+        { const s16x4 a = vtr(_v0), b = vtr(_v0 + 1024); const bf16x8 vf = (bf16x8){a[0], a[1], a[2], a[3], b[0], b[1], b[2], b[3]}; oT0 = __builtin_amdgcn_mfma_f32_32x32x16_bf16(vf, p0, oT0, 0, 0, 0); } \
+        { const s16x4 a = vtr(_v1), b = vtr(_v1 + 1024); const bf16x8 vf = (bf16x8){a[0], a[1], a[2], a[3], b[0], b[1], b[2], b[3]}; oT1 = __builtin_amdgcn_mfma_f32_32x32x16_bf16(vf, p0, oT1, 0, 0, 0); } \
+        { const s16x4 a = vtr(_v0 + 2048), b = vtr(_v0 + 3072); const bf16x8 vf = (bf16x8){a[0], a[1], a[2], a[3], b[0], b[1], b[2], b[3]}; oT0 = __builtin_amdgcn_mfma_f32_32x32x16_bf16(vf, p1, oT0, 0, 0, 0); } \
+        { const s16x4 a = vtr(_v1 + 2048), b = vtr(_v1 + 3072); const bf16x8 vf = (bf16x8){a[0], a[1], a[2], a[3], b[0], b[1], b[2], b[3]}; oT1 = __builtin_amdgcn_mfma_f32_32x32x16_bf16(vf, p1, oT1, 0, 0, 0); } } while (0)
+#define ATT_SOFTMAX_PV(NT, sA, sB) do { \
+        float _tm = sA[0]; _Pragma("unroll") for (int _r = 1; _r < 16; ++_r) _tm = fmaxf(_tm, sA[_r]); \
+        if (NT == 2) { _Pragma("unroll") for (int _r = 0; _r < 16; ++_r) _tm = fmaxf(_tm, sB[_r]); } \
         _tm = fmaxf(_tm, __shfl_xor(_tm, 32)); \
         if (__any(_tm > m_run)) { const float _mn = fmaxf(m_run, _tm), _al = fexp2(m_run - _mn); m_run = _mn; l_run *= _al; \
             _Pragma("unroll") for (int _r = 0; _r < 16; ++_r) { oT0[_r] *= _al; oT1[_r] *= _al; } } \
-        float _sum = 0.f; _Pragma("unroll") for (int _r = 0; _r < 16; ++_r) { s[_r] = fexp2(s[_r] - m_run); _sum += s[_r]; } \
-        l_run += _sum; \
-        u32x4 _p0, _p1; _p0.x = cvt_pk_bf16(s[0], s[1]); _p0.y = cvt_pk_bf16(s[2], s[3]); _p0.z = cvt_pk_bf16(s[4], s[5]); _p0.w = cvt_pk_bf16(s[6], s[7]); \
-        _p1.x = cvt_pk_bf16(s[8], s[9]); _p1.y = cvt_pk_bf16(s[10], s[11]); _p1.z = cvt_pk_bf16(s[12], s[13]); _p1.w = cvt_pk_bf16(s[14], s[15]); \
-        const bf16x8 _pb0 = __builtin_bit_cast(bf16x8, _p0), _pb1 = __builtin_bit_cast(bf16x8, _p1); \
-        { const s16x4 a = vtr(vtb), b = vtr(vtb + 8 * KS); const bf16x8 vf = (bf16x8){a[0], a[1], a[2], a[3], b[0], b[1], b[2], b[3]}; oT0 = __builtin_amdgcn_mfma_f32_32x32x16_bf16(vf, _pb0, oT0, 0, 0, 0); } \
-        { const s16x4 a = vtr(vtb + 16 * KS), b = vtr(vtb + 24 * KS); const bf16x8 vf = (bf16x8){a[0], a[1], a[2], a[3], b[0], b[1], b[2], b[3]}; oT0 = __builtin_amdgcn_mfma_f32_32x32x16_bf16(vf, _pb1, oT0, 0, 0, 0); } \
-        { const s16x4 a = vtr(vtb + 64), b = vtr(vtb + 64 + 8 * KS); const bf16x8 vf = (bf16x8){a[0], a[1], a[2], a[3], b[0], b[1], b[2], b[3]}; oT1 = __builtin_amdgcn_mfma_f32_32x32x16_bf16(vf, _pb0, oT1, 0, 0, 0); } \
-        { const s16x4 a = vtr(vtb + 64 + 16 * KS), b = vtr(vtb + 64 + 24 * KS); const bf16x8 vf = (bf16x8){a[0], a[1], a[2], a[3], b[0], b[1], b[2], b[3]}; oT1 = __builtin_amdgcn_mfma_f32_32x32x16_bf16(vf, _pb1, oT1, 0, 0, 0); } \
+        float _sum = 0.f, _sum2 = 0.f; _Pragma("unroll") for (int _r = 0; _r < 16; ++_r) { sA[_r] = fexp2(sA[_r] - m_run); _sum += sA[_r]; } \
+        if (NT == 2) { _Pragma("unroll") for (int _r = 0; _r < 16; ++_r) { sB[_r] = fexp2(sB[_r] - m_run); _sum2 += sB[_r]; } } \
+        l_run += _sum + _sum2; \
+        bf16x8 _pa0, _pa1; ATT_PACK(_pa0, _pa1, sA); ATT_PV(0, _pa0, _pa1); \
+        if (NT == 2) { bf16x8 _pb0, _pb1; ATT_PACK(_pb0, _pb1, sB); ATT_PV(1, _pb0, _pb1); } \
     } while (0)
 #define ATT_WRITE_O(orow) do { \
         _Pragma("unroll") for (int _g = 0; _g < 4; ++_g) { \
             u32x2 w0, w1; w0.x = cvt_pk_bf16(oT0[4 * _g] * inv, oT0[4 * _g + 1] * inv); w0.y = cvt_pk_bf16(oT0[4 * _g + 2] * inv, oT0[4 * _g + 3] * inv); \
             w1.x = cvt_pk_bf16(oT1[4 * _g] * inv, oT1[4 * _g + 1] * inv); w1.y = cvt_pk_bf16(oT1[4 * _g + 2] * inv, oT1[4 * _g + 3] * inv); \
             *(u32x2*)((orow) + 8 * _g + 4 * hi) = w0; *(u32x2*)((orow) + 32 + 8 * _g + 4 * hi) = w1; } } while (0)
+#define ATT_LANE_SETUP() \
+    const int q32 = lane & 31, hi = lane >> 5; \
+    const int wst = (lane >> 3) * 128 + (((lane & 7) ^ ((lane >> 3) & 7)) << 4);                         \
+    const int kx = hi ^ (q32 & 7);                                                                        \
+    const int vb0 = (4 * hi + ((lane & 15) >> 2)) * 128 + (((2 * ((lane >> 4) & 1) + ((lane & 3) >> 1)) ^ ((4 * hi + ((lane & 15) >> 2)) & 7)) << 4) + 8 * (lane & 1);
 
 __device__ __forceinline__ void attnA_unit(int u, const bf16_t* proj, bf16_t* og, float* lse, int S, LAS unsigned char* wl, int lane) {
-    const int q32 = lane & 31, hi = lane >> 5;
+    ATT_LANE_SETUP()
     const int g = u / 2048, rem = u % 2048, h = rem / 512, idx = rem % 512;
     const int per_seq = S / 32, seq = idx / per_seq, ii = idx % per_seq;
     const int dsh = 2 * g, dl = 1 << dsh;
     const int r = ii & (dl - 1), c = ii >> dsh, L = S >> dsh;
-    const int hd = 4 * g + h, qcol = hd * 64, kcol = 768 + hd * 64, vcol = 1536 + hd * 64;
+    const int hd = 4 * g + h;
+    const bf16_t* kbase = proj + (size_t)(12 + hd) * HSL; const bf16_t* vbase = proj + (size_t)(24 + hd) * HSL;
     const size_t seqbase = (size_t)seq * S;
+    const size_t pbase = seqbase + (size_t)r * L;
     const int qm = 32 * c + q32;
     const size_t qtok = seqbase + (size_t)qm * dl + r;
     bf16x8 qr[4];
 #pragma unroll
-    for (int d = 0; d < 4; ++d) qr[d] = *(const bf16x8*)(proj + qtok * INW + qcol + 16 * d + 8 * hi);
+    for (int d = 0; d < 4; ++d) qr[d] = *(const bf16x8*)(proj + (size_t)hd * HSL + (pbase + qm) * 64 + 16 * d + 8 * hi);
     const int m0 = 32 * c - 64;
-    LAS const unsigned char* vtb = wl + 32 * KS + (4 * hi + ((lane & 15) >> 2)) * KS + (16 * ((lane >> 4) & 1) + 4 * (lane & 3)) * 2;
     float m_run = -1e29f, l_run = 0.f;
-    f32x16 oT0 = (f32x16){0.f,0.f,0.f,0.f,0.f,0.f,0.f,0.f,0.f,0.f,0.f,0.f,0.f,0.f,0.f,0.f}, oT1 = oT0;
+    f32x16 oT0 = F16Z, oT1 = F16Z;
     KVRegs Ra, Rb;
-#define TOKA(t) (seqbase + (size_t)min(max(m0 + 32 * (t) + _rowi, 0), L - 1) * dl + r)
-#define A_TILE(t) do { \
-        f32x16 s; ATT_QK(s); \
-        const int kb0 = m0 + 32 * (t); \
+#define TOKA(t) (pbase + (size_t)min(max(m0 + 32 * (t) + _rowi, 0), L - 1))
+#define A_MASK(s, t) do { const int kb0 = m0 + 32 * (t); \
         if (kb0 < 0 || kb0 + 32 > L) { \
             _Pragma("unroll") for (int rr = 0; rr < 16; ++rr) { const int km = kb0 + crow(rr, hi); const int dk = km - qm; \
                 const bool ok = (km >= 0) && (km < L) && (dk <= 64) && (dk >= -64); s[rr] = ok ? s[rr] : NEGBIG; } \
@@ -400,15 +435,15 @@
             _Pragma("unroll") for (int rr = 0; rr < 16; ++rr) s[rr] = (crow(rr, hi) >= q32) ? s[rr] : NEGBIG; \
         } else if ((t) == 4) { \
             _Pragma("unroll") for (int rr = 0; rr < 16; ++rr) s[rr] = (crow(rr, hi) <= q32) ? s[rr] : NEGBIG; \
-        } \
-        ATT_SOFTMAX_PV(s); } while (0)
+        } } while (0)
     ATT_LOAD(Ra, TOKA(0)); ATT_LOAD(Rb, TOKA(1));
-    ATT_STORE(Ra); ATT_LOAD(Ra, TOKA(2)); A_TILE(0);
-    ATT_STORE(Rb); ATT_LOAD(Rb, TOKA(3)); A_TILE(1);
-    ATT_STORE(Ra); ATT_LOAD(Ra, TOKA(4)); A_TILE(2);
-    ATT_STORE(Rb); A_TILE(3);
-    ATT_STORE(Ra); A_TILE(4);
-#undef A_TILE
+    ATT_STORE(Ra, 0); ATT_STORE(Rb, 1); ATT_LOAD(Ra, TOKA(2)); ATT_LOAD(Rb, TOKA(3));
+    { f32x16 s0, s1; ATT_QK(s0, 0); ATT_QK(s1, 1); A_MASK(s0, 0); A_MASK(s1, 1); ATT_SOFTMAX_PV(2, s0, s1); }
+    ATT_STORE(Ra, 0); ATT_STORE(Rb, 1); ATT_LOAD(Ra, TOKA(4));
+    { f32x16 s0, s1; ATT_QK(s0, 0); ATT_QK(s1, 1); A_MASK(s0, 2); A_MASK(s1, 3); ATT_SOFTMAX_PV(2, s0, s1); }
+    ATT_STORE(Ra, 0);
+    { f32x16 s0; ATT_QK(s0, 0); A_MASK(s0, 4); ATT_SOFTMAX_PV(1, s0, s0); }
+#undef A_MASK
 #undef TOKA
     const float lt = l_run + __shfl_xor(l_run, 32);
     const float inv = frcp(lt);
@@ -418,57 +453,47 @@
 }
 
 __device__ __forceinline__ void attnB_unit(int u, const bf16_t* proj, bf16_t* ob, int S, LAS unsigned char* wl, LAS const float* rpbL, int lane) {
-    const int q32 = lane & 31, hi = lane >> 5;
+    ATT_LANE_SETUP()
     const int h = u / 512, idx = u % 512;
     const int per_seq = S / 32, seq = idx / per_seq, ii = idx % per_seq;
     const int rp = ii >> 2, cc = ii & 3, rows = S / 64;
     const int ri0 = 2 * rp, qrow = ri0 + (q32 >> 4), qcolg = 16 * cc + (q32 & 15);
-    const int qcol = 2304 + h * 64, kcol = 2816 + h * 64, vcol = 3328 + h * 64;
+    const bf16_t* kbase = proj + (size_t)(44 + h) * HSL; const bf16_t* vbase = proj + (size_t)(52 + h) * HSL;
     const size_t seqbase = (size_t)seq * S;
     const size_t qtok = seqbase + (size_t)qrow * 64 + qcolg;
     bf16x8 qr[4];
 #pragma unroll
-    for (int d = 0; d < 4; ++d) qr[d] = *(const bf16x8*)(proj + qtok * INW + qcol + 16 * d + 8 * hi);
+    for (int d = 0; d < 4; ++d) qr[d] = *(const bf16x8*)(proj + (size_t)(36 + h) * HSL + qtok * 64 + 16 * d + 8 * hi);
     const int w0 = (cc == 0) ? 0 : (cc == 1) ? 8 : (cc == 2) ? 24 : 32;
     const int rs0 = min(max(ri0 - 4, 0), rows - 8), rs1 = min(max(ri0 - 3, 0), rows - 8);
     const int ntile = rs1 + 8 - rs0;
     const int rsq = min(max(qrow - 4, 0), rows - 8), csq = min(max(qcolg - 8, 0), 48);
-    LAS const unsigned char* vtb = wl + 32 * KS + (4 * hi + ((lane & 15) >> 2)) * KS + (16 * ((lane >> 4) & 1) + 4 * (lane & 3)) * 2;
     LAS const float* rb = rpbL + h * 465;
     const unsigned vmaskh = (0xFFFFu << (csq - w0)) >> (4 * hi);
     float m_run = -1e29f, l_run = 0.f;
-    f32x16 oT0 = (f32x16){0.f,0.f,0.f,0.f,0.f,0.f,0.f,0.f,0.f,0.f,0.f,0.f,0.f,0.f,0.f,0.f}, oT1 = oT0;
+    f32x16 oT0 = F16Z, oT1 = F16Z;
     KVRegs Ra, Rb;
 #define TOKB(t) (seqbase + (size_t)(rs0 + (t)) * 64 + w0 + _rowi)
-#define B_TILE(t) do { \
-        f32x16 s; ATT_QK(s); \
-        const int kr = rs0 + (t); \
-        const bool rowok = (kr >= rsq) && (kr < rsq + 8); \
+#define B_MASK(s, t) do { const int kr = rs0 + (t); const bool rowok = (kr >= rsq) && (kr < rsq + 8); \
         LAS const float* rbt = rb + ((kr - qrow + 7) * 31 + (w0 - qcolg + 15) + 4 * hi); \
-        const unsigned mh = rowok ? vmaskh : 0u; \
-        float bv[16]; \
-        _Pragma("unroll") for (int rr = 0; rr < 16; ++rr) bv[rr] = rbt[(rr & 3) + 8 * (rr >> 2)];     \
-        _Pragma("unroll") for (int rr = 0; rr < 16; ++rr) { const int ko = (rr & 3) + 8 * (rr >> 2); \
-            const float sb = s[rr] + bv[rr]; s[rr] = (mh & (1u << ko)) ? sb : NEGBIG; } \
-        ATT_SOFTMAX_PV(s); } while (0)
+        const unsigned mh = rowok ? vmaskh : 0u; float bv[16]; \
+        _Pragma("unroll") for (int rr = 0; rr < 16; ++rr) bv[rr] = rbt[(rr & 3) + 8 * (rr >> 2)]; \
+        _Pragma("unroll") for (int rr = 0; rr < 16; ++rr) { const int ko = (rr & 3) + 8 * (rr >> 2); const float sb = s[rr] + bv[rr]; s[rr] = (mh & (1u << ko)) ? sb : NEGBIG; } } while (0)
+#define B_PAIR(t) do { f32x16 s0, s1; ATT_QK(s0, 0); ATT_QK(s1, 1); B_MASK(s0, (t)); B_MASK(s1, (t) + 1); ATT_SOFTMAX_PV(2, s0, s1); } while (0)
     ATT_LOAD(Ra, TOKB(0)); ATT_LOAD(Rb, TOKB(1));
-    ATT_STORE(Ra); ATT_LOAD(Ra, TOKB(2)); B_TILE(0);
-    ATT_STORE(Rb); ATT_LOAD(Rb, TOKB(3)); B_TILE(1);
-    ATT_STORE(Ra); ATT_LOAD(Ra, TOKB(4)); B_TILE(2);
-    ATT_STORE(Rb); ATT_LOAD(Rb, TOKB(5)); B_TILE(3);
-    ATT_STORE(Ra); ATT_LOAD(Ra, TOKB(6)); B_TILE(4);
-    ATT_STORE(Rb); ATT_LOAD(Rb, TOKB(7)); B_TILE(5);
-    ATT_STORE(Ra); if (ntile > 8) { ATT_LOAD(Ra, TOKB(8)); } B_TILE(6);
-    ATT_STORE(Rb); B_TILE(7);
-    if (ntile > 8) { ATT_STORE(Ra); B_TILE(8); }
-#undef B_TILE
+    ATT_STORE(Ra, 0); ATT_STORE(Rb, 1); ATT_LOAD(Ra, TOKB(2)); ATT_LOAD(Rb, TOKB(3)); B_PAIR(0);
+    ATT_STORE(Ra, 0); ATT_STORE(Rb, 1); ATT_LOAD(Ra, TOKB(4)); ATT_LOAD(Rb, TOKB(5)); B_PAIR(2);
+    ATT_STORE(Ra, 0); ATT_STORE(Rb, 1); ATT_LOAD(Ra, TOKB(6)); ATT_LOAD(Rb, TOKB(7)); B_PAIR(4);
+    ATT_STORE(Ra, 0); ATT_STORE(Rb, 1); if (ntile > 8) { ATT_LOAD(Ra, TOKB(8)); } B_PAIR(6);
+    if (ntile > 8) { ATT_STORE(Ra, 0); f32x16 s0; ATT_QK(s0, 0); B_MASK(s0, 8); ATT_SOFTMAX_PV(1, s0, s0); }
+#undef B_PAIR
+#undef B_MASK
 #undef TOKB
     const float lt = l_run + __shfl_xor(l_run, 32);
     const float inv = frcp(lt);
     bf16_t* orow = ob + qtok * 512 + h * 64;
     ATT_WRITE_O(orow);
 }
-
 
 #define XB_TMO      128
 #define XB_XCNT(j)  (256  + 64 * (j))
@@ -544,7 +569,7 @@
 
         constexpr int ch = CH; constexpr int S = (CH == 0) ? 8192 : 16384;
         const bf16_t* Hc = H + (size_t)ch * TC * DM;
-        { pg8::Gemm g{Hc, Win, TC, INW, DM}; SO.init(TC, INW, G, blockIdx.x); EpiProj E{proj, rope, bgate, S - 1}; pg8::gemm_phase(lds, g, SO, E); }
+        { pg8::Gemm g{Hc, Win, TC, INW, DM}; SO.init(TC, INW, G, blockIdx.x); EpiProj E{proj, rope, bgate, S - 1, (S == 8192) ? 13 : 14}; pg8::gemm_phase(lds, g, SO, E); }
         GSYNC();
         {
             LAS unsigned char* wl = lds + wid * WAVE_LDS;
@@ -574,8 +599,8 @@
             }
         }
         GSYNC();
-        { pg8::Gemm g{oa, Wa, TC, DM, 256}; SO.init(TC, DM, G, blockIdx.x); EpiGate<false> E{Z, proj, GOFF}; pg8::gemm_phase(lds, g, SO, E); }
-        { pg8::Gemm g{ob, Wb, TC, DM, 512}; SO.init(TC, DM, G, blockIdx.x); EpiGate<true> E{Z, proj, GOFF + DM}; pg8::gemm_phase(lds, g, SO, E); }
+        { pg8::Gemm g{oa, Wa, TC, DM, 256}; SO.init(TC, DM, G, blockIdx.x); EpiGate<false> E{Z, proj, 0}; pg8::gemm_phase(lds, g, SO, E); }
+        { pg8::Gemm g{ob, Wb, TC, DM, 512}; SO.init(TC, DM, G, blockIdx.x); EpiGate<true> E{Z, proj, DM}; pg8::gemm_phase(lds, g, SO, E); }
         GSYNC();
         { pg8::Gemm g{Z, Wout, TC, DM, DM}; SO.init(TC, DM, G, blockIdx.x); EpiPlain E{Dbuf + (size_t)ch * TC * DM, DM}; pg8::gemm_phase(lds, g, SO, E); }
 
@@ -596,10 +621,11 @@
     bf16_t* H = (bf16_t*)(ws + WS_H); bf16_t* A1 = (bf16_t*)(ws + WS_A1); bf16_t* Dbuf = (bf16_t*)(ws + WS_D); bf16_t* XB = (bf16_t*)(ws + WS_XB);
     bf16_t* proj = (bf16_t*)(ws + WS_PROJ); bf16_t* og = (bf16_t*)(ws + WS_OG); bf16_t* oa = (bf16_t*)(ws + WS_OA); bf16_t* ob = (bf16_t*)(ws + WS_OB); bf16_t* Z = (bf16_t*)(ws + WS_Z);
     float* out = a.out;
-    volatile LAS unsigned* xst = (volatile LAS unsigned*)(lds + 131072 + 8192);
+    volatile LAS unsigned* xst = (volatile LAS unsigned*)(lds + 131072 + 15360);
     if (tid < 2) xst[tid] = 0u;
     __syncthreads();
     const XcdBarrier xbar = xcd_barrier_post((unsigned*)(ws + WS_BAR), xst);
+    grid.sync();
 
     {
         LAS float* scr = (LAS float*)(lds + wid * 16384);
@@ -622,7 +648,7 @@
         }
         row_pass<false, true, false, false>(x_p, x_s, nullptr, nullptr, nullptr, 0.f, nullptr, nullptr, a.in[2], H, lane, gw, NGW);
     }
-    CGSYNC();
+    GSYNC();
     pg8::StaticOrder SO;
     { pg8::Gemm g{H, Wgu1, TALL, 2 * FF, DM}; SO.init(TALL, 2 * FF, G, blockIdx.x); EpiSwiglu E{A1}; pg8::gemm_phase(lds, g, SO, E); }
     GSYNC();
```

Result: no change. 2.822 ms (-1.0%).
